# Kernel optimization log

Measured on AMD Instinct MI355X. Metric: run time of the kernel, lower is better.

## Reference

```python
"""Hybrid decoder layer (one layer, full-sequence causal pass).

x (BATCH, SEQ, D_MODEL) -> y (BATCH, SEQ, D_MODEL)

x = x + 1/2 * SwiGLU_1(RMSNorm(x))                       # macaron half-step FFN
h = RMSNorm(x)
one combined input projection h @ w_in -> columns for
  [FoX q | FoX k | FoX v | FoX forget logits | DSA q | DSA k | DSA v |
   indexer q | indexer k | indexer head weights | gate A | gate B]
branch A: forgetting attention (QK-norm, cumulative log-forget bias), 128-query blocks
branch B: DSA sparse attention (indexer top-k, gathered keys, shared MQA k/v head,
          QK-norm, T5 relative-position bias)
merged = sigmoid(gate A) * (o_A @ w_branch_a) + sigmoid(gate B) * (o_B @ w_branch_b)
x = x + merged @ w_out
x = x + 1/2 * SwiGLU_2(RMSNorm(x))                       # macaron half-step FFN
"""
import math
import jax, jax.numpy as jnp
from jax import lax

D_MODEL = 1024
BATCH = 16
SEQ = 2048
DEPTH = 1

HEAD_DIM = 64
N_HEADS_FOX = 8
N_HEADS_DSA = 8
N_IDX_HEADS = 8
IDX_DIM = 64
TOPK_MAX = 256
Q_BLOCK = 128
N_BUCKETS = 32
MAX_DISTANCE = 128
D_FF = 2816
EPS = 1e-6
NEG_INF = -1e30

FOX_W = N_HEADS_FOX * HEAD_DIM
DSA_W = N_HEADS_DSA * HEAD_DIM
IDX_Q_W = N_IDX_HEADS * IDX_DIM
IN_SPLITS = (FOX_W, FOX_W, FOX_W, N_HEADS_FOX,
             DSA_W, HEAD_DIM, HEAD_DIM,
             IDX_Q_W, IDX_DIM, N_IDX_HEADS,
             D_MODEL, D_MODEL)
IN_WIDTH = 3 * FOX_W + N_HEADS_FOX + DSA_W + 2 * HEAD_DIM + IDX_Q_W + IDX_DIM + N_IDX_HEADS + 2 * D_MODEL


def rms_norm(x, g):
    xf = x.astype(jnp.float32)
    y = xf * lax.rsqrt(jnp.mean(xf * xf, axis=-1, keepdims=True) + EPS)
    return (y * g.astype(jnp.float32)).astype(x.dtype)


def swiglu_ffn(x, g, w_gate, w_up, w_down):
    h = rms_norm(x, g)
    return (jax.nn.silu(h @ w_gate) * (h @ w_up)) @ w_down


def t5_causal_bucket(rel):
    """rel = t - s >= 0 (int32) -> bucket id in [0, N_BUCKETS)."""
    max_exact = N_BUCKETS // 2
    relf = jnp.maximum(rel, 1).astype(jnp.float32)
    large = max_exact + (jnp.log(relf / max_exact) / math.log(MAX_DISTANCE / max_exact)
                         * (N_BUCKETS - max_exact)).astype(jnp.int32)
    large = jnp.minimum(large, N_BUCKETS - 1)
    return jnp.where(rel < max_exact, rel, large)


def split_columns(z):
    outs, off = [], 0
    for w in IN_SPLITS:
        outs.append(z[..., off:off + w])
        off += w
    return outs


def fox_attention(q, k, v, log_f):
    """Forgetting attention. q,k,v: (B,S,H,Dh); log_f: (B,S,H) float32.
    logit[t,s] = q_t.k_s/sqrt(Dh) + sum_{s<j<=t} log f_j, causal."""
    S = q.shape[1]
    cum = jnp.cumsum(log_f, axis=1).transpose(0, 2, 1)
    scale = HEAD_DIM ** -0.5
    outs = []
    for start in range(0, S, Q_BLOCK):
        end = start + Q_BLOCK
        logits = jnp.einsum('bqhd,bkhd->bhqk', q[:, start:end], k[:, :end]).astype(jnp.float32) * scale
        logits = logits + cum[:, :, start:end, None] - cum[:, :, None, :end]
        qpos = jnp.arange(start, end)[:, None]
        kpos = jnp.arange(end)[None, :]
        logits = jnp.where(kpos <= qpos, logits, NEG_INF)
        p = jax.nn.softmax(logits, axis=-1).astype(v.dtype)
        outs.append(jnp.einsum('bhqk,bkhd->bqhd', p, v[:, :end]))
    return jnp.concatenate(outs, axis=1)


def dsa_attention(q, k, v, q_idx, k_idx, w_idx, rel_bias):
    """DSA sparse attention. q: (B,S,H,Dh); k,v: (B,S,Dh) shared head;
    q_idx: (B,S,Hi,Di); k_idx: (B,S,Di); w_idx: (B,S,Hi); rel_bias: (N_BUCKETS,H).
    I[t,s] = sum_h w[t,h] relu(q_idx[t,h].k_idx[s]); keep top-k causal keys, gather them."""
    S = q.shape[1]
    topk = min(TOPK_MAX, S // 4)
    scale = HEAD_DIM ** -0.5
    idx_scale = IDX_DIM ** -0.5
    w = w_idx.astype(jnp.float32) * (N_IDX_HEADS ** -0.5)
    gather = jax.vmap(lambda arr, ind: arr[ind])
    outs = []
    for start in range(0, S, Q_BLOCK):
        end = start + Q_BLOCK
        n_keys = min(S, max(end, topk))
        qpos = jnp.arange(start, end)
        kpos = jnp.arange(n_keys)
        causal = kpos[None, :] <= qpos[:, None]
        s_idx = jax.nn.relu(jnp.einsum('bqhd,bkd->bqhk', q_idx[:, start:end],
                                       k_idx[:, :n_keys]).astype(jnp.float32) * idx_scale)
        score = jnp.einsum('bqhk,bqh->bqk', s_idx, w[:, start:end])
        score = jnp.where(causal[None], score, NEG_INF)
        _, sel = lax.top_k(score, topk)
        valid = sel <= qpos[None, :, None]
        k_sel = gather(k, sel)
        v_sel = gather(v, sel)
        logits = jnp.einsum('bqhd,bqkd->bhqk', q[:, start:end], k_sel).astype(jnp.float32) * scale
        bucket = t5_causal_bucket(jnp.maximum(qpos[None, :, None] - sel, 0))
        bias = rel_bias.astype(jnp.float32)[bucket]
        logits = logits + bias.transpose(0, 3, 1, 2)
        logits = jnp.where(valid[:, None], logits, NEG_INF)
        p = jax.nn.softmax(logits, axis=-1).astype(v.dtype)
        outs.append(jnp.einsum('bhqk,bqkd->bqhd', p, v_sel))
    return jnp.concatenate(outs, axis=1)


def setup_inputs(seed: int = 0) -> dict:
    key = jax.random.key(seed)
    ks = jax.random.split(key, 24)
    f32 = jnp.float32

    def dense(k, fan_in, fan_out):
        return jax.random.normal(k, (fan_in, fan_out), f32) * fan_in ** -0.5

    def gain(k, n):
        return 1.0 + 0.02 * jax.random.normal(k, (n,), f32)

    return {
        "x": jax.random.normal(ks[0], (BATCH, SEQ, D_MODEL), f32),
        "ffn1_norm": gain(ks[1], D_MODEL),
        "ffn1_w_gate": dense(ks[2], D_MODEL, D_FF),
        "ffn1_w_up": dense(ks[3], D_MODEL, D_FF),
        "ffn1_w_down": dense(ks[4], D_FF, D_MODEL),
        "mix_norm": gain(ks[5], D_MODEL),
        "w_in": dense(ks[6], D_MODEL, IN_WIDTH),
        "b_forget": 1.0 + 0.1 * jax.random.normal(ks[7], (N_HEADS_FOX,), f32),
        "fox_q_norm": gain(ks[8], HEAD_DIM),
        "fox_k_norm": gain(ks[9], HEAD_DIM),
        "dsa_q_norm": gain(ks[10], HEAD_DIM),
        "dsa_k_norm": gain(ks[11], HEAD_DIM),
        "rel_bias": 0.5 * jax.random.normal(ks[12], (N_BUCKETS, N_HEADS_DSA), f32),
        "w_branch_a": dense(ks[13], FOX_W, D_MODEL),
        "w_branch_b": dense(ks[14], DSA_W, D_MODEL),
        "w_out": dense(ks[15], D_MODEL, D_MODEL),
        "ffn2_norm": gain(ks[16], D_MODEL),
        "ffn2_w_gate": dense(ks[17], D_MODEL, D_FF),
        "ffn2_w_up": dense(ks[18], D_MODEL, D_FF),
        "ffn2_w_down": dense(ks[19], D_FF, D_MODEL),
    }


def reference(x, ffn1_norm, ffn1_w_gate, ffn1_w_up, ffn1_w_down, mix_norm, w_in, b_forget,
              fox_q_norm, fox_k_norm, dsa_q_norm, dsa_k_norm, rel_bias,
              w_branch_a, w_branch_b, w_out, ffn2_norm, ffn2_w_gate, ffn2_w_up, ffn2_w_down):
    B, S, _ = x.shape
    for _layer in range(DEPTH):
        x = x + 0.5 * swiglu_ffn(x, ffn1_norm, ffn1_w_gate, ffn1_w_up, ffn1_w_down)

        h = rms_norm(x, mix_norm)
        (fq, fk, fv, ff, dq, dk, dv, iq, ik, iw, ga, gb) = split_columns(h @ w_in)

        fq = rms_norm(fq.reshape(B, S, N_HEADS_FOX, HEAD_DIM), fox_q_norm)
        fk = rms_norm(fk.reshape(B, S, N_HEADS_FOX, HEAD_DIM), fox_k_norm)
        fv = fv.reshape(B, S, N_HEADS_FOX, HEAD_DIM)
        log_f = jax.nn.log_sigmoid((ff + b_forget).astype(jnp.float32))
        o_a = fox_attention(fq, fk, fv, log_f).reshape(B, S, FOX_W)

        dq = rms_norm(dq.reshape(B, S, N_HEADS_DSA, HEAD_DIM), dsa_q_norm)
        dk = rms_norm(dk, dsa_k_norm)
        iq = iq.reshape(B, S, N_IDX_HEADS, IDX_DIM)
        o_b = dsa_attention(dq, dk, dv, iq, ik, iw, rel_bias).reshape(B, S, DSA_W)

        merged = jax.nn.sigmoid(ga) * (o_a @ w_branch_a) + jax.nn.sigmoid(gb) * (o_b @ w_branch_b)
        x = x + merged @ w_out

        x = x + 0.5 * swiglu_ffn(x, ffn2_norm, ffn2_w_gate, ffn2_w_up, ffn2_w_down)
    return x
```

## Files before the change

### kernel.hip

```cpp
#include <hip/hip_runtime.h>
#include <hip/hip_bf16.h>
#include <cstdio>
#include <cstdint>

#ifndef MK_N_LAUNCHES
#define MK_N_LAUNCHES 1
#endif
#ifndef MK_STOP_AFTER
#define MK_STOP_AFTER 99
#endif

constexpr int BATCH = 16, SEQ = 2048, DM = 1024, TOK = BATCH * SEQ;
constexpr int DFF = 2816, NGU = 2 * DFF;
constexpr int NIN = 4864, IN_W = 4816;
constexpr int NHEAD = 8, HD = 64, HW = NHEAD * HD;
constexpr int TOPK = 256;
constexpr float EPS = 1e-6f;
constexpr float LOG2E = 1.4426950408889634f;
constexpr float C2 = 0.125f * LOG2E;
constexpr float NEGBIG = -1e30f;

namespace pg8 {
#define PG8_LAS __attribute__((address_space(3)))
typedef unsigned short bf16_t;
typedef short bf16x8 __attribute__((ext_vector_type(8)));
typedef float f32x4 __attribute__((ext_vector_type(4)));
typedef unsigned u32x4 __attribute__((ext_vector_type(4)));
typedef unsigned u32x2 __attribute__((ext_vector_type(2)));
constexpr int BM = 256, BK = 64, HALF = 128, HTB = HALF * BK * 2  , STAGE_BYTES = 8 * HTB, NXCD = 8, WGM = 4;

__host__ __device__ __forceinline__ int lds_byte(int r, int c) { const int st = (r >> 4) * 2 + (c >> 5), rr = r & 15, cc = c & 31, ob = rr * 64 + cc * 2; return st * 1024 + (ob ^ (((ob >> 9) & 1) << 5)); }
__host__ __device__ __forceinline__ void stage_rc(int b, int& R, int& C) { const int st = b / 1024, sb = b % 1024, swz = sb ^ (((sb >> 9) & 1) << 5); R = (st >> 1) * 16 + swz / 64; C = (st & 1) * 32 + (swz % 64) / 2; }
__host__ __device__ __forceinline__ int perm32(int rho) { const int n = rho >> 4, i = rho & 15; return 8 * (i >> 2) + 4 * n + (i & 3); }

struct Unit { int pm, pn, sel, par; };
struct Gemm { const bf16_t* A; const bf16_t* Bt; int M, N, K; const bf16_t* A2; const bf16_t* Bt2; };

struct StaticOrder {
    int nM, nN, nwg, G, c;
    __host__ __device__ void init(int M, int N, int G_, int c_) { nM = M / BM; nN = N / BM; nwg = nM * nN; G = G_; c = c_; }
    __host__ __device__ bool next(int i, Unit& u) const {
        const long L = (long)i * G + c; if (L >= nwg) return false;
        int wgid = (int)L; { const int q = nwg / NXCD, r = nwg % NXCD, xcd = wgid % NXCD, off = wgid / NXCD; wgid = (xcd < r ? xcd * (q + 1) : r * (q + 1) + (xcd - r) * q) + off; }
        const int nig = WGM * nN, gid = wgid / nig, fm = gid * WGM, gsz = (nM - fm) < WGM ? (nM - fm) : WGM;
        u.pm = fm + ((wgid % nig) % gsz); u.pn = (wgid % nig) / gsz; u.sel = 0; return true;
    }
    __device__ __forceinline__ void a_ready(const Unit&) const {}
    __device__ __forceinline__ void done(const Unit&) const {}
};
struct PairOrder {
    StaticOrder so;
    __host__ __device__ bool next(int i, Unit& u) const { if (!so.next(i >> 1, u)) return false; u.sel = i & 1; return true; }
    __device__ __forceinline__ void a_ready(const Unit&) const {}
    __device__ __forceinline__ void done(const Unit&) const {}
};

__device__ __forceinline__ unsigned cvt_pk_bf16(float lo, float hi) { unsigned r; asm volatile("v_cvt_pk_bf16_f32 %0, %1, %2" : "=v"(r) : "v"(lo), "v"(hi)); return r; }
__device__ __forceinline__ u32x4 pack8(const f32x4 a, const f32x4 b) { u32x4 w; w.x = cvt_pk_bf16(a[0], a[1]); w.y = cvt_pk_bf16(a[2], a[3]); w.z = cvt_pk_bf16(b[0], b[1]); w.w = cvt_pk_bf16(b[2], b[3]); return w; }
__device__ __forceinline__ float bf_lo(unsigned w) { return __uint_as_float(w << 16); }
__device__ __forceinline__ float bf_hi(unsigned w) { return __uint_as_float(w & 0xffff0000u); }
constexpr int BF_LDS = 131072 + 512  , RSTD_LDS = 131072 + 1024, GAIN_LDS = RSTD_LDS + 2048;
constexpr int RSTAT_S = GAIN_LDS + 1024;
__device__ __forceinline__ void rowstat_dma(const float* ss, int pm, PG8_LAS unsigned char* lds, int wid, int lane) {
    const char* g = (const char*)(ss + (size_t)pm * BM * 16) + wid * 1024 + lane * 16;
#pragma unroll
    for (int i = 0; i < 2; ++i) __builtin_amdgcn_global_load_lds((const unsigned*)(g + i * 8192), (PG8_LAS unsigned*)(lds + RSTAT_S + wid * 1024 + i * 8192), 16, 0, 0);
}
__device__ __forceinline__ void rowstat_fold(PG8_LAS unsigned char* lds, int par, int tid) {
    const PG8_LAS f32x4* p = (const PG8_LAS f32x4*)(lds + RSTAT_S + (tid >> 1) * 64 + (tid & 1) * 32); const f32x4 a = p[0], b = p[1];
    float t = ((a[0] + a[1]) + (a[2] + a[3])) + ((b[0] + b[1]) + (b[2] + b[3]));
    t += __shfl_xor(t, 1);
    if ((tid & 1) == 0) *(PG8_LAS float*)(lds + RSTD_LDS + par * 1024 + 4 * (tid >> 1)) = __builtin_amdgcn_rsqf(t * (1.0f / 1024.0f) + 1e-6f);
}
__device__ __forceinline__ float rstd_lds(const PG8_LAS unsigned char* lds, int par, int rit) { return *(const PG8_LAS float*)(lds + RSTD_LDS + par * 1024 + 4 * rit); }
__device__ __forceinline__ float rstd_of(const float* p, int fq) { const f32x4 a = *(const f32x4*)(p + 4 * fq); float ss = (a[0] + a[1]) + (a[2] + a[3]);
    ss += __shfl_xor(ss, 16); ss += __shfl_xor(ss, 32);
    return __builtin_amdgcn_rsqf(ss * (1.0f / 1024.0f) + 1e-6f); }
__device__ __forceinline__ float sigmoid_f(float v) { return __builtin_amdgcn_rcpf(1.0f + __builtin_amdgcn_exp2f(-1.4426950408889634f * v)); }

template <bool NORMED> struct EpiGateUp {
    static constexpr bool PERM = true, AFTER_DRAIN = false, CHAIN = false, ROWSTAT = !NORMED;
    bf16_t* H; const float* ss; PG8_LAS unsigned char* lds;
    __device__ __forceinline__ void operator()(const f32x4 (&acc)[2][2][4][2], const Unit& u, int wr, int wc, int fr, int fq) const {
        const int row0 = u.pm * BM + wr * 64 + fr, col0 = u.pn * HALF + wc * 32 + 8 * fq;
#pragma unroll
        for (int ai = 0; ai < 2; ++ai)
#pragma unroll
            for (int m = 0; m < 4; ++m) { const int row = row0 + ai * HALF + m * 16; const float rs = NORMED ? 1.0f : rstd_lds(lds, u.par, wr * 64 + fr + ai * HALF + m * 16);
                f32x4 hv[2];
#pragma unroll
                for (int n = 0; n < 2; ++n) { const f32x4 g = acc[ai][0][m][n] * rs, up = acc[ai][1][m][n] * rs;
                    const f32x4 a = g * (-1.4426950408889634f); f32x4 ex;
#pragma unroll
                    for (int e = 0; e < 4; ++e) ex[e] = __builtin_amdgcn_exp2f(a[e]);
                    const f32x4 dn = ex + 1.0f; f32x4 rc;
#pragma unroll
                    for (int e = 0; e < 4; ++e) rc[e] = __builtin_amdgcn_rcpf(dn[e]);
                    hv[n] = (g * up) * rc; }
                __builtin_nontemporal_store(pack8(hv[0], hv[1]), (u32x4*)(H + (size_t)row * 2816 + col0)); }
    }
};
template <bool BASE_B, bool WRITE_B, bool WRITE_F, int SCALE2> struct EpiRes {
    static constexpr bool PERM = true, AFTER_DRAIN = false, CHAIN = false, ROWSTAT = false;
    const float* basef; float* outf; bf16_t* XB; float* ssn;
    __device__ __forceinline__ void operator()(const f32x4 (&acc)[2][2][4][2], const Unit& u, int wr, int wc, int fr, int fq) const {
        const int row0 = u.pm * BM + wr * 64 + fr, col0 = u.pn * BM + wc * 32 + 8 * fq; constexpr float scale = 0.5f * SCALE2;
        u32x4 bw[2][4][2]; f32x4 bf0[2][4][2], bf1[2][4][2];
#define EPIRES_LOAD(ai) do { _Pragma("unroll") for (int m = 0; m < 4; ++m) _Pragma("unroll") for (int bj = 0; bj < 2; ++bj) { const size_t off = (size_t)(row0 + (ai) * HALF + m * 16) * 1024 + col0 + bj * HALF; \
            if (BASE_B) bw[ai][m][bj] = *(const u32x4*)(XB + off); else { bf0[ai][m][bj] = *(const f32x4*)(basef + off); bf1[ai][m][bj] = *(const f32x4*)(basef + off + 4); } } } while (0)
#define EPIRES_COMP(ai) do { _Pragma("unroll") for (int m = 0; m < 4; ++m) { float sq = 0.f; \
            _Pragma("unroll") for (int bj = 0; bj < 2; ++bj) { f32x4 b0, b1; \
                if (BASE_B) { const u32x4 w_ = bw[ai][m][bj]; b0 = (f32x4){bf_lo(w_.x), bf_hi(w_.x), bf_lo(w_.y), bf_hi(w_.y)}; b1 = (f32x4){bf_lo(w_.z), bf_hi(w_.z), bf_lo(w_.w), bf_hi(w_.w)}; } \
                else { b0 = bf0[ai][m][bj]; b1 = bf1[ai][m][bj]; } \
                const f32x4 o0 = b0 + acc[ai][bj][m][0] * scale, o1 = b1 + acc[ai][bj][m][1] * scale; ov0[m][bj] = o0; ov1[m][bj] = o1; \
                if (WRITE_B) sq += (o0[0] * o0[0] + o0[1] * o0[1]) + (o0[2] * o0[2] + o0[3] * o0[3]) + (o1[0] * o1[0] + o1[1] * o1[1]) + (o1[2] * o1[2] + o1[3] * o1[3]); } \
            if (WRITE_B) { sq += __shfl_xor(sq, 16); sq += __shfl_xor(sq, 32); } sqv[m] = sq; } } while (0)
#define EPIRES_STORE(ai) do { _Pragma("unroll") for (int m = 0; m < 4; ++m) { const int row = row0 + (ai) * HALF + m * 16; \
            _Pragma("unroll") for (int bj = 0; bj < 2; ++bj) { const size_t off = (size_t)row * 1024 + col0 + bj * HALF; \
                if (WRITE_F) { __builtin_nontemporal_store(ov0[m][bj], (f32x4*)(outf + off)); __builtin_nontemporal_store(ov1[m][bj], (f32x4*)(outf + off + 4)); } \
                if (WRITE_B) *(u32x4*)(XB + off) = pack8(ov0[m][bj], ov1[m][bj]); } \
            if (WRITE_B) { if (fq == 0) ssn[(size_t)row * 16 + u.pn * 4 + wc] = sqv[m]; } } } while (0)
        f32x4 ov0[4][2], ov1[4][2]; float sqv[4];
        EPIRES_LOAD(0); __builtin_amdgcn_sched_barrier(0);
        if (BASE_B) { EPIRES_LOAD(1); __builtin_amdgcn_sched_barrier(0); }
        EPIRES_COMP(0); __builtin_amdgcn_sched_barrier(0);
        if (!BASE_B) { EPIRES_LOAD(1); __builtin_amdgcn_sched_barrier(0); }
        EPIRES_STORE(0); __builtin_amdgcn_sched_barrier(0);
        EPIRES_COMP(1); __builtin_amdgcn_sched_barrier(0);
        EPIRES_STORE(1);
#undef EPIRES_LOAD
#undef EPIRES_COMP
#undef EPIRES_STORE
    }
};
struct EpiBranch {
    static constexpr bool PERM = true, AFTER_DRAIN = false, CHAIN = true, ROWSTAT = false;
    const bf16_t* GA; const bf16_t* GB; bf16_t* MG;
    __device__ __forceinline__ void operator()(f32x4 (&acc)[2][2][4][2], const Unit& u, int wr, int wc, int fr, int fq) const {
        const int row0 = u.pm * BM + wr * 64 + fr, col0 = u.pn * BM + wc * 32 + 8 * fq; const bf16_t* G = u.sel ? GB : GA;
        u32x4 gwv[2][4][2];
#pragma unroll
        for (int ai = 0; ai < 2; ++ai)
#pragma unroll
            for (int m = 0; m < 4; ++m)
#pragma unroll
                for (int bj = 0; bj < 2; ++bj) gwv[ai][m][bj] = *(const u32x4*)(G + (size_t)(row0 + ai * HALF + m * 16) * 1024 + col0 + bj * HALF);
        __builtin_amdgcn_sched_barrier(0);
#pragma unroll
        for (int ai = 0; ai < 2; ++ai)
#pragma unroll
            for (int m = 0; m < 4; ++m) { const size_t off = (size_t)(row0 + ai * HALF + m * 16) * 1024 + col0;
#pragma unroll
                for (int bj = 0; bj < 2; ++bj) { const u32x4 gw = gwv[ai][m][bj];
                    f32x4 v0 = acc[ai][bj][m][0], v1 = acc[ai][bj][m][1];
                    v0[0] *= bf_lo(gw.x); v0[1] *= bf_hi(gw.x); v0[2] *= bf_lo(gw.y); v0[3] *= bf_hi(gw.y); v1[0] *= bf_lo(gw.z); v1[1] *= bf_hi(gw.z); v1[2] *= bf_lo(gw.w); v1[3] *= bf_hi(gw.w);
                    if (u.sel) *(u32x4*)(MG + off + bj * HALF) = pack8(v0, v1);
                    else { acc[ai][bj][m][0] = v0; acc[ai][bj][m][1] = v1; } } }
    }
};
struct EpiWin {
    static constexpr bool PERM = true, AFTER_DRAIN = false, CHAIN = false, ROWSTAT = true;
    const float* ss; bf16_t *FQ, *FK, *FV, *DQ, *DK, *DV, *IQ, *IK, *GA, *GB; float* LOGF2; float* IWS;
    const float* bforget; PG8_LAS unsigned char* lds;
    __device__ __forceinline__ void operator()(const f32x4 (&acc)[2][2][4][2], const Unit& u, int wr, int wc, int fr, int fq) const {
        const int g = u.pn * 4 + wc; const int row0 = u.pm * BM + wr * 64 + fr;
        if (g == 43) {
#pragma unroll
            for (int ai = 0; ai < 2; ++ai)
#pragma unroll
                for (int m = 0; m < 4; ++m) { const int row = row0 + ai * HALF + m * 16; const float rs = rstd_lds(lds, u.par, wr * 64 + fr + ai * HALF + m * 16);
                    const f32x4 v0 = acc[ai][0][m][0] * rs, v1 = acc[ai][0][m][1] * rs;
                    if (fq == 0) { const int b = row >> 11, s = row & 2047;
#pragma unroll
                        for (int e = 0; e < 8; ++e) { const float z = (e < 4 ? v0[e & 3] : v1[e & 3]) + *(const PG8_LAS float*)(lds + BF_LDS + 4 * e);
                            const float t = __builtin_amdgcn_exp2f(-__builtin_fabsf(z) * LOG2E);
                            LOGF2[(size_t)(b * 8 + e) * SEQ + s] = __builtin_fminf(z, 0.f) * LOG2E - __builtin_amdgcn_logf(1.0f + t); } }
                    else if (fq == 1) { const float sc = 0.35355339059327373f * 0.125f;
                        *(f32x4*)(IWS + (size_t)row * 8) = v0 * sc; *(f32x4*)(IWS + (size_t)row * 8 + 4) = v1 * sc; } }
            return;
        }
        if (g >= 44) {
            const int cbg = (g - 44) * 32 + 8 * fq;
#pragma unroll
            for (int ai = 0; ai < 2; ++ai)
#pragma unroll
                for (int m = 0; m < 4; ++m) { const int row = row0 + ai * HALF + m * 16; const float rs = rstd_lds(lds, u.par, wr * 64 + fr + ai * HALF + m * 16);
                    f32x4 rr[2], sb[2];
#pragma unroll
                    for (int n = 0; n < 2; ++n)
#pragma unroll
                        for (int e = 0; e < 4; ++e) { float za = acc[ai][0][m][n][e] * rs, zb = acc[ai][1][m][n][e] * rs;
                            za = __builtin_fminf(__builtin_fmaxf(za, -30.f), 30.f); zb = __builtin_fminf(__builtin_fmaxf(zb, -30.f), 30.f);
                            const float ea = __builtin_amdgcn_exp2f(-1.4426950408889634f * za), eb = __builtin_amdgcn_exp2f(-1.4426950408889634f * zb);
                            sb[n][e] = __builtin_amdgcn_rcpf(1.0f + eb); rr[n][e] = (1.0f + eb) * __builtin_amdgcn_rcpf(1.0f + ea); }
                    __builtin_nontemporal_store(pack8(rr[0], rr[1]), (u32x4*)(GA + (size_t)row * 1024 + cbg)); __builtin_nontemporal_store(pack8(sb[0], sb[1]), (u32x4*)(GB + (size_t)row * 1024 + cbg)); }
            return;
        }
        int mode; bf16_t* dst; int pitch, cb; int gain = 0; float osc = 1.f;
        if (g < 8)       { mode = 1; dst = FQ; pitch = 512; cb = g * 64; gain = 0; osc = C2; }
        else if (g < 16) { mode = 1; dst = FK; pitch = 512; cb = (g - 8) * 64; gain = 1; }
        else if (g < 24) { mode = 0; dst = FV; pitch = 512; cb = (g - 16) * 64; }
        else if (g < 32) { mode = 1; dst = DQ; pitch = 512; cb = (g - 24) * 64; gain = 2; osc = C2; }
        else if (g == 32) { mode = 1; dst = DK; pitch = 64; cb = 0; gain = 3; }
        else if (g == 33) { mode = 0; dst = DV; pitch = 64; cb = 0; }
        else if (g < 42) { mode = 0; dst = IQ; pitch = 512; cb = (g - 34) * 64; }
        else             { mode = 0; dst = IK; pitch = 64; cb = 0; }
        f32x4 gv[2][2];
#pragma unroll
        for (int bj = 0; bj < 2; ++bj)
#pragma unroll
            for (int n = 0; n < 2; ++n) gv[bj][n] = (mode == 1) ? *(const PG8_LAS f32x4*)(lds + GAIN_LDS + 4 * (gain * 64 + 32 * bj + 8 * fq + 4 * n)) : (f32x4){1.f, 1.f, 1.f, 1.f};
#pragma unroll
        for (int ai = 0; ai < 2; ++ai)
#pragma unroll
            for (int m = 0; m < 4; ++m) { const int row = row0 + ai * HALF + m * 16; const float rs = rstd_lds(lds, u.par, wr * 64 + fr + ai * HALF + m * 16);
                f32x4 v[2][2]; float sq = 0.f;
#pragma unroll
                for (int bj = 0; bj < 2; ++bj)
#pragma unroll
                    for (int n = 0; n < 2; ++n) { v[bj][n] = acc[ai][bj][m][n] * rs; const f32x4 t = v[bj][n]; sq += (t[0] * t[0] + t[1] * t[1]) + (t[2] * t[2] + t[3] * t[3]); }
                if (mode == 1) { sq += __shfl_xor(sq, 16); sq += __shfl_xor(sq, 32); const float r = __builtin_amdgcn_rsqf(sq * (1.0f / 64.0f) + 1e-6f) * osc;
#pragma unroll
                    for (int bj = 0; bj < 2; ++bj)
#pragma unroll
                        for (int n = 0; n < 2; ++n) v[bj][n] = v[bj][n] * r * gv[bj][n]; }
                bf16_t* rowp = dst + (size_t)row * pitch + cb + 8 * fq;
#pragma unroll
                for (int bj = 0; bj < 2; ++bj) *(u32x4*)(rowp + 32 * bj) = pack8(v[bj][0], v[bj][1]); }
    }
};

template <class Epi, class Sched, bool ALIGN_EPI = false, bool SP2 = false>
__device__ __forceinline__ void gemm_phase(PG8_LAS unsigned char* lds, const Gemm g, const Sched& S, const Epi& E, const int wid, const int lane) {
    const int tid = wid * 64 + lane, wr = wid >> 2, wc = wid & 3, fr = lane & 15, fq = lane >> 4;
    const int K = g.K, nt = K / BK;
    unsigned voffA[2], voffB[2];
#pragma unroll
    for (int i = 0; i < 2; ++i) { int R, C; stage_rc(tid * 16 + i * 8192, R, C); const int Rb = Epi::PERM ? ((R & ~31) + perm32(R & 31)) : R;
        voffA[i] = (unsigned)(R * K + C) * 2u; voffB[i] = (unsigned)(Rb * K + C) * 2u; }
    const size_t kstep = (size_t)(BK * 2);
    const size_t hstep = (size_t)HALF * K * 2;
    const size_t tstep = 2 * hstep;
    const unsigned ldsw = (unsigned)wid * 1024u;
    const int aoff = lds_byte(wr * 64 + fr, fq * 8), boff = lds_byte(wc * 32 + fr, fq * 8);
#define PG8_SA(b, h) (((b) * 2 + (h)) * HTB)
#define PG8_SB(b, h) ((4 + (b) * 2 + (h)) * HTB)
#define PG8_STAGE(bufoff, gbase, voff) do { _Pragma("unroll") for (int _i = 0; _i < 2; ++_i) \
        __builtin_amdgcn_global_load_lds((const unsigned*)((const char*)(gbase) + (voff)[_i]), (PG8_LAS unsigned*)(lds + (bufoff) + ldsw + _i * 8192), 16, 0, 0); } while (0)
#define PG8_LDA(dst, b, h) do { _Pragma("unroll") for (int m = 0; m < 4; ++m) _Pragma("unroll") for (int k = 0; k < 2; ++k) dst[m][k] = *(const PG8_LAS bf16x8*)(lds + PG8_SA(b, h) + aoff + m * 2048 + k * 1024); } while (0)
#define PG8_LDB(dst, b, h) do { _Pragma("unroll") for (int n = 0; n < 2; ++n) _Pragma("unroll") for (int k = 0; k < 2; ++k) dst[n][k] = *(const PG8_LAS bf16x8*)(lds + PG8_SB(b, h) + boff + n * 2048 + k * 1024); } while (0)
#define PG8_MMA(ai, bj, At, Bt) do { __builtin_amdgcn_s_setprio(1); _Pragma("unroll") for (int m = 0; m < 4; ++m) _Pragma("unroll") for (int n = 0; n < 2; ++n) _Pragma("unroll") for (int k = 0; k < 2; ++k) \
        acc[ai][bj][m][n] = __builtin_amdgcn_mfma_f32_16x16x32_bf16(Bt[n][k], At[m][k], acc[ai][bj][m][n], 0, 0, 0); __builtin_amdgcn_s_setprio(0); } while (0)
#define PG8_WAIT_V(n) asm volatile("s_waitcnt vmcnt(" #n ")" ::: "memory")
#define PG8_WAIT_L(n) asm volatile("s_waitcnt lgkmcnt(" #n ")" ::: "memory")
#define PG8_BAR __builtin_amdgcn_s_barrier()
#define PG8_SCHED __builtin_amdgcn_sched_barrier(0)
    Unit cur, nxt; int ui = 0;
    if (!S.next(0, cur)) return;
    f32x4 acc[2][2][4][2];
#pragma unroll
    for (int a = 0; a < 2; ++a)
#pragma unroll
        for (int b = 0; b < 2; ++b)
#pragma unroll
            for (int m = 0; m < 4; ++m)
#pragma unroll
                for (int n = 0; n < 2; ++n) acc[a][b][m][n] = (f32x4){0.f, 0.f, 0.f, 0.f};
    bf16x8 At[4][2], B0[2][2], B1[2][2];
    const char* cA = (const char*)(cur.sel ? g.A2 : g.A) + (size_t)cur.pm * tstep; const char* cB = (const char*)(cur.sel ? g.Bt2 : g.Bt) + (size_t)cur.pn * tstep;
    S.a_ready(cur);
    if constexpr (Epi::ROWSTAT) rowstat_dma(E.ss, cur.pm, lds, wid, lane);
    if constexpr (SP2) {
        PG8_STAGE(PG8_SB(0, 0), cB, voffB); PG8_STAGE(PG8_SB(0, 1), cB + hstep, voffB); PG8_STAGE(PG8_SA(0, 0), cA, voffA); PG8_STAGE(PG8_SA(0, 1), cA + hstep, voffA);
        if (wr == 1) PG8_BAR;
        PG8_WAIT_V(2); PG8_BAR;
        PG8_STAGE(PG8_SB(1, 0), cB + kstep, voffB); PG8_STAGE(PG8_SA(1, 0), cA + kstep, voffA); PG8_STAGE(PG8_SB(1, 1), cB + hstep + kstep, voffB);
        PG8_WAIT_V(6); PG8_BAR;
    } else {
        PG8_STAGE(PG8_SB(0, 0), cB, voffB); PG8_STAGE(PG8_SA(0, 0), cA, voffA); PG8_STAGE(PG8_SB(0, 1), cB + hstep, voffB); PG8_STAGE(PG8_SA(0, 1), cA + hstep, voffA);
        if (wr == 1) PG8_BAR;
        PG8_WAIT_V(4); PG8_BAR;
        PG8_STAGE(PG8_SB(1, 0), cB + kstep, voffB); PG8_STAGE(PG8_SA(1, 0), cA + kstep, voffA); PG8_STAGE(PG8_SB(1, 1), cB + hstep + kstep, voffB);
        PG8_WAIT_V(6); PG8_BAR;
    }
    if constexpr (Epi::ROWSTAT) rowstat_fold(lds, 0, tid);
    for (;;) {
        const bool has_next = S.next(ui + 1, nxt);
        const char* nA = has_next ? (const char*)(nxt.sel ? g.A2 : g.A) + (size_t)nxt.pm * tstep : cA; const char* nB = has_next ? (const char*)(nxt.sel ? g.Bt2 : g.Bt) + (size_t)nxt.pn * tstep : cB;
        for (int t = 0; t < nt; t += 2) {
            const bool last = (t == nt - 2);
            const char* a1 = cA + (size_t)(t + 1) * kstep;
            const char* a2 = last ? nA : cA + (size_t)(t + 2) * kstep; const char* b2 = last ? nB : cB + (size_t)(t + 2) * kstep;
            const char* a3 = a2 + kstep; const char* b3 = b2 + kstep;
            if (last && has_next) { S.a_ready(nxt); if constexpr (Epi::ROWSTAT) rowstat_dma(E.ss, nxt.pm, lds, wid, lane); }
            if constexpr (SP2) {
            PG8_LDB(B0, 0, 0); PG8_LDB(B1, 0, 1); PG8_SCHED; PG8_LDA(At, 0, 0); PG8_STAGE(PG8_SA(1, 1), a1 + hstep, voffA);
            PG8_WAIT_V(8); PG8_WAIT_L(0); PG8_BAR; PG8_MMA(0, 0, At, B0); PG8_MMA(0, 1, At, B1); PG8_BAR; PG8_SCHED;
            PG8_LDA(At, 0, 1); PG8_STAGE(PG8_SB(0, 0), b2, voffB); PG8_STAGE(PG8_SB(0, 1), b2 + hstep, voffB); PG8_STAGE(PG8_SA(0, 0), a2, voffA);
            PG8_WAIT_V(8); PG8_WAIT_L(0); PG8_BAR; PG8_MMA(1, 0, At, B0); PG8_MMA(1, 1, At, B1); PG8_BAR; PG8_SCHED;
            PG8_LDB(B0, 1, 0); PG8_LDB(B1, 1, 1); PG8_SCHED; PG8_LDA(At, 1, 0); PG8_STAGE(PG8_SA(0, 1), a2 + hstep, voffA);
            PG8_WAIT_V(8); PG8_WAIT_L(0); PG8_BAR; PG8_MMA(0, 0, At, B0); PG8_MMA(0, 1, At, B1); PG8_BAR; PG8_SCHED;
            PG8_LDA(At, 1, 1); PG8_STAGE(PG8_SB(1, 0), b3, voffB); PG8_STAGE(PG8_SB(1, 1), b3 + hstep, voffB); PG8_STAGE(PG8_SA(1, 0), a3, voffA);
            PG8_WAIT_V(8); PG8_WAIT_L(0); PG8_BAR; PG8_MMA(1, 0, At, B0); PG8_MMA(1, 1, At, B1); PG8_BAR; PG8_SCHED;
            } else {
            PG8_LDB(B0, 0, 0); PG8_SCHED; PG8_LDA(At, 0, 0); PG8_STAGE(PG8_SA(1, 1), a1 + hstep, voffA);
            PG8_WAIT_L(8); PG8_BAR; PG8_WAIT_L(0); PG8_MMA(0, 0, At, B0); PG8_BAR; PG8_SCHED;
            PG8_LDB(B1, 0, 1); PG8_STAGE(PG8_SB(0, 0), b2, voffB);
            PG8_BAR; PG8_WAIT_L(0); PG8_MMA(0, 1, At, B1); PG8_BAR;
            PG8_LDA(At, 0, 1); PG8_STAGE(PG8_SA(0, 0), a2, voffA);
            PG8_BAR; PG8_WAIT_L(0); PG8_MMA(1, 0, At, B0); PG8_BAR; PG8_SCHED;
            PG8_STAGE(PG8_SB(0, 1), b2 + hstep, voffB);
            PG8_WAIT_V(6); PG8_BAR; PG8_MMA(1, 1, At, B1); PG8_BAR;
            PG8_LDB(B0, 1, 0); PG8_SCHED; PG8_LDA(At, 1, 0); PG8_STAGE(PG8_SA(0, 1), a2 + hstep, voffA);
            PG8_WAIT_L(8); PG8_BAR; PG8_WAIT_L(0); PG8_MMA(0, 0, At, B0); PG8_BAR; PG8_SCHED;
            PG8_LDB(B1, 1, 1); PG8_STAGE(PG8_SB(1, 0), b3, voffB);
            PG8_BAR; PG8_WAIT_L(0); PG8_MMA(0, 1, At, B1); PG8_BAR;
            PG8_LDA(At, 1, 1); PG8_STAGE(PG8_SA(1, 0), a3, voffA);
            PG8_BAR; PG8_WAIT_L(0); PG8_MMA(1, 0, At, B0); PG8_BAR; PG8_SCHED;
            PG8_STAGE(PG8_SB(1, 1), b3 + hstep, voffB);
            PG8_WAIT_V(6); PG8_BAR; PG8_MMA(1, 1, At, B1); PG8_BAR;
            }
        }
        if constexpr (ALIGN_EPI) { if (wr == 0) PG8_BAR; }
        cur.par = ui & 1;
        if constexpr (!Epi::AFTER_DRAIN) { E(acc, cur, wr, wc, fr, fq); S.done(cur); }
        if (!has_next) break;
        if constexpr (Epi::ROWSTAT) rowstat_fold(lds, (ui + 1) & 1, tid);
        if (!(Epi::CHAIN && cur.sel == 0)) {
#pragma unroll
        for (int a = 0; a < 2; ++a)
#pragma unroll
            for (int b = 0; b < 2; ++b)
#pragma unroll
                for (int m = 0; m < 4; ++m)
#pragma unroll
                    for (int n = 0; n < 2; ++n) acc[a][b][m][n] = (f32x4){0.f, 0.f, 0.f, 0.f};
        }
        cur = nxt; cA = nA; cB = nB; ++ui;
        if constexpr (ALIGN_EPI) { if (wr == 1) PG8_BAR; }
    }
    PG8_WAIT_V(0);
    if constexpr (!ALIGN_EPI) { if (wr == 0) PG8_BAR; }
    PG8_BAR;
    if constexpr (Epi::AFTER_DRAIN) { E.fused(acc, cur, wr, wc, fr, fq, lds, wid, lane); S.done(cur); }
#undef PG8_SA
#undef PG8_SB
#undef PG8_STAGE
#undef PG8_LDA
#undef PG8_LDB
#undef PG8_MMA
#undef PG8_WAIT_V
#undef PG8_WAIT_L
#undef PG8_BAR
#undef PG8_SCHED
}
}

constexpr int NWAVES = 8, NTHREADS = NWAVES * 64;
constexpr int NPHASE = 10;
constexpr int N_LAUNCHES = MK_N_LAUNCHES;
constexpr size_t MiB = 1u << 20, KiB = 1u << 10;
constexpr size_t WS_CTL = 0, CTL_ZERO_BYTES = 64 * KiB;
constexpr size_t WS_WGU1 = 1 * MiB, WS_WD1 = 12 * MiB, WS_WIN = 17 * MiB + 512 * KiB, WS_WA = 27 * MiB, WS_WB = 28 * MiB, WS_WOUT = 29 * MiB, WS_WGU2 = 31 * MiB, WS_WD2 = 42 * MiB;
constexpr size_t WS_XB = 48 * MiB;
constexpr size_t WS_SS = 488 * MiB;
constexpr size_t WS_LOGF = 112 * MiB + 512 * KiB, WS_CUM = 113 * MiB + 512 * KiB, WS_IW = 114 * MiB + 512 * KiB;
constexpr size_t WS_SEL = 116 * MiB;
constexpr size_t WS_FQ = 124 * MiB, WS_DQ = 156 * MiB, WS_FK = 188 * MiB, WS_FV = 220 * MiB, WS_IQ = 252 * MiB, WS_DK = 284 * MiB, WS_DV = 288 * MiB, WS_IK = 292 * MiB, WS_GA = 296 * MiB, WS_GB = 360 * MiB;
constexpr size_t WS_H = 124 * MiB;
constexpr size_t WS_MG = 424 * MiB, WS_END = 494 * MiB;
static_assert(WS_H + (size_t)TOK * DFF * 2 <= WS_MG && WS_GB + (size_t)TOK * DM * 2 <= WS_MG && WS_XB + (size_t)TOK * DM * 2 <= WS_LOGF && WS_SS + (size_t)3 * TOK * 64 <= WS_END, "ws map");
constexpr int CW_BAR = 4096;
constexpr int RING_BYTES = 131072, LDSCTL_OFF = RING_BYTES, MISC_OFF = LDSCTL_OFF + 320, LDS_BYTES = 155648;

#define GAS __attribute__((address_space(1)))
#define LAS __attribute__((address_space(3)))
typedef unsigned short bf16;
typedef unsigned v4u __attribute__((ext_vector_type(4)));
typedef unsigned v2u __attribute__((ext_vector_type(2)));
typedef float f32x4 __attribute__((ext_vector_type(4)));
typedef float f32x16 __attribute__((ext_vector_type(16)));
typedef short bf16x8 __attribute__((ext_vector_type(8)));
typedef short s16x4 __attribute__((ext_vector_type(4)));
typedef GAS unsigned gu32;
#define RLX_AGENT __ATOMIC_RELAXED, __HIP_MEMORY_SCOPE_AGENT
#define LDS_WAIT() asm volatile("s_waitcnt lgkmcnt(0)" ::: "memory")
#define VM_WAIT() asm volatile("s_waitcnt vmcnt(0)" ::: "memory")
__device__ __forceinline__ unsigned pkbf(float lo, float hi) { return pg8::cvt_pk_bf16(lo, hi); }

#define XB_TMO      128
#define XB_XCNT(j)  (256  + 64 * (j))
#define XB_XSUB(j)  (1280 + 64 * (j))
#define XB_XGEN(j)  (2304 + 64 * (j))
#define XB_TOP      3328
#define XB_TOPGEN   3392
#define XCD_BAR_WORDS 3456
#define XB_SPIN_CAP (1u << 20)
__device__ __forceinline__ unsigned xb_ld(unsigned* p)              { return __hip_atomic_load(p, __ATOMIC_RELAXED, __HIP_MEMORY_SCOPE_AGENT); }
__device__ __forceinline__ unsigned xb_add(unsigned* p, unsigned v) { return __hip_atomic_fetch_add(p, v, __ATOMIC_RELAXED, __HIP_MEMORY_SCOPE_AGENT); }
__device__ __forceinline__ unsigned xb_xcc_id() { return (unsigned)__builtin_amdgcn_s_getreg((3 << 11) | 20) & 0xFu; }
#define XB_SPIN(cond, bar) do { unsigned _sp = 0; while (cond) { __builtin_amdgcn_s_sleep(1); \
    if ((++_sp & 255u) == 0u) { if (xb_ld(&(bar)[XB_TMO])) break; if (_sp > XB_SPIN_CAP) { atomicAdd(&(bar)[XB_TMO], 1u); break; } } } } while (0)
__device__ __forceinline__ int fresh_lane() { int l; asm volatile("v_mbcnt_lo_u32_b32 %0, -1, 0\n\tv_mbcnt_hi_u32_b32 %0, -1, %0" : "=v"(l)); return l; }
struct XcdBarrier { unsigned* bar; unsigned x; volatile LAS unsigned* st; };
__device__ __forceinline__ XcdBarrier xcd_barrier_post(unsigned* bar, volatile LAS unsigned* st, bool t0) {
    XcdBarrier b; b.bar = bar; b.x = xb_xcc_id(); b.st = st;
    if (t0) (void)xb_add(&bar[XB_XCNT(b.x)], 1u);
    return b;
}
__device__ __forceinline__ void xcd_barrier_complete(unsigned* bar, unsigned x, unsigned& nloc, unsigned& nx) {
    const unsigned G = gridDim.x * gridDim.y * gridDim.z;
    unsigned sum, cnt, mine, sp = 0u;
    for (;;) {
        sum = 0u; cnt = 0u; mine = 0u;
#pragma unroll
        for (unsigned j = 0; j < 16; ++j) { const unsigned c = xb_ld(&bar[XB_XCNT(j)]); sum += c; cnt += (c > 0u) ? 1u : 0u; mine = (j == x) ? c : mine; }
        if (sum == G) break;
        __builtin_amdgcn_s_sleep(1);
        if ((++sp & 255u) == 0u) { if (xb_ld(&bar[XB_TMO])) break; if (sp > XB_SPIN_CAP) { atomicAdd(&bar[XB_TMO], 1u); break; } }
    }
    nloc = mine > 0u ? mine : 1u; nx = cnt > 0u ? cnt : 1u;
}
__device__ __forceinline__ void xcd_barrier(const XcdBarrier& b, bool t0) {
    asm volatile("s_waitcnt vmcnt(0)" ::: "memory");
    __syncthreads();
    if (t0) {
        unsigned* bar = b.bar;
        __builtin_amdgcn_s_waitcnt(0);
        unsigned nloc = b.st[0], nx = b.st[1];
        if (nloc == 0u) { xcd_barrier_complete(bar, b.x, nloc, nx); b.st[0] = nloc; b.st[1] = nx; }
        const unsigned old = xb_add(&bar[XB_XSUB(b.x)], 1u);
        const unsigned gen = old / nloc;
        if (old + 1u == (gen + 1u) * nloc) {
            __builtin_amdgcn_fence(__ATOMIC_RELEASE, "agent");
            asm volatile("s_waitcnt vmcnt(0)" ::: "memory");
            const unsigned og = xb_add(&bar[XB_TOP], 1u);
            const unsigned tg = og / nx;
            if (og + 1u == (tg + 1u) * nx) xb_add(&bar[XB_TOPGEN], 1u);
            else XB_SPIN(xb_ld(&bar[XB_TOPGEN]) == tg, bar);
            __builtin_amdgcn_fence(__ATOMIC_ACQUIRE, "agent");
            xb_add(&bar[XB_XGEN(b.x)], 1u);
            asm volatile("s_waitcnt vmcnt(0)" ::: "memory");
        } else {
            XB_SPIN(xb_ld(&bar[XB_XGEN(b.x)]) == gen, bar);
            __builtin_amdgcn_fence(__ATOMIC_ACQUIRE, "agent");
            asm volatile("s_waitcnt vmcnt(0)" ::: "memory");
        }
    }
    __syncthreads();
}

__device__ __forceinline__ float wave_sum(float v) {
#pragma unroll
    for (int o = 1; o < 64; o <<= 1) v += __shfl_xor(v, o);
    return v;
}
struct MapIdent { __device__ __forceinline__ int operator()(int c) const { return c; } };
struct MapGU { int up; __device__ __forceinline__ int operator()(int c) const { return (c >> 7) * 256 + up * 128 + (c & 127); } };
struct MapWin { __device__ __forceinline__ int operator()(int c) const {
    int g, d;
    if (c < 1536) { g = c >> 6; d = c & 63; }
    else if (c < 1544) { g = 43; d = c - 1536; }
    else if (c < 2056) { const int e = c - 1544; g = 24 + (e >> 6); d = e & 63; }
    else if (c < 2184) { const int e = c - 2056; g = 32 + (e >> 6); d = e & 63; }
    else if (c < 2696) { const int e = c - 2184; g = 34 + (e >> 6); d = e & 63; }
    else if (c < 2760) { g = 42; d = c - 2696; }
    else if (c < 2768) { g = 43; d = 8 + (c - 2760); }
    else if (c < 3792) { const int e = c - 2768; g = 44 + (e >> 5); d = e & 31; }
    else { const int e = c - 3792; g = 44 + (e >> 5); d = 32 + (e & 31); }
    return (g >> 2) * 256 + (d >> 5) * 128 + (g & 3) * 32 + (d & 31); } };
template <class Map>
__device__ __forceinline__ void p0_transpose_item(const float* W, int K, int N, const float* gain, bf16* WT, const Map map, LAS float* scr, int item, int lane) {
    const int nblk = (N + 31) / 32, kb = item / nblk, nb = item % nblk, k0 = 64 * kb, n0 = 32 * nb;
    const int c4 = (lane & 7) * 4, nc = n0 + c4; const bool ok = nc < N;
#pragma unroll
    for (int i = 0; i < 8; ++i) { const int kk = 8 * i + (lane >> 3);
        const f32x4 v = ok ? __builtin_nontemporal_load((const f32x4*)(W + (size_t)(k0 + kk) * N + nc)) : (f32x4){0.f, 0.f, 0.f, 0.f};
        LAS float* sp = scr + kk * 33 + c4; sp[0] = v[0]; sp[1] = v[1]; sp[2] = v[2]; sp[3] = v[3]; }
    LDS_WAIT(); asm volatile("" ::: "memory");
    const int c = lane & 7;
    f32x4 g0 = (f32x4){1.f, 1.f, 1.f, 1.f}, g1 = g0;
    if (gain) { g0 = *(const f32x4*)(gain + k0 + 8 * c); g1 = *(const f32x4*)(gain + k0 + 8 * c + 4); }
#pragma unroll
    for (int j = 0; j < 4; ++j) { const int n = (lane >> 3) + 8 * j; const LAS float* s = scr + (8 * c) * 33 + n;
        if (n0 + n < N) { v4u o; o.x = pkbf(s[0 * 33] * g0[0], s[1 * 33] * g0[1]); o.y = pkbf(s[2 * 33] * g0[2], s[3 * 33] * g0[3]); o.z = pkbf(s[4 * 33] * g1[0], s[5 * 33] * g1[1]); o.w = pkbf(s[6 * 33] * g1[2], s[7 * 33] * g1[3]);
            *(GAS v4u*)(WT + (size_t)map(n0 + n) * K + k0 + 8 * c) = o; } }
    LDS_WAIT(); asm volatile("" ::: "memory");
}
struct P0Args { const float *x, *n1, *wg1, *wu1, *wd1, *nm, *win, *wa, *wb, *wout, *n2, *wg2, *wu2, *wd2; bf16 *Wgu1, *Wd1, *Win, *Wa, *Wb, *Wout, *Wgu2, *Wd2, *XB; float* SS; };
__device__ __forceinline__ void p0_prologue(const P0Args& a, LAS unsigned char* lds, int vcu, int G, int wave, int lane) {
    LAS float* scr = (LAS float*)(lds + wave * 16384);
    const int gw = vcu * NWAVES + wave, NGW = G * NWAVES;
    constexpr int I_GU = (DM / 64) * (DFF / 32), I_D = (DFF / 64) * (DM / 32), I_IN = (DM / 64) * ((IN_W + 31) / 32), I_BR = (HW / 64) * (DM / 32), I_O = (DM / 64) * (DM / 32);
    constexpr int NITEMS = 6 * I_GU + I_IN + 2 * I_BR + I_O;
    static_assert(I_GU == I_D, "items");
    for (int it = gw; it < NITEMS; it += NGW) {
        int r = it;
        if (r < I_GU) { p0_transpose_item(a.wg1, DM, DFF, a.n1, a.Wgu1, MapGU{0}, scr, r, lane); continue; } r -= I_GU;
        if (r < I_GU) { p0_transpose_item(a.wu1, DM, DFF, a.n1, a.Wgu1, MapGU{1}, scr, r, lane); continue; } r -= I_GU;
        if (r < I_D)  { p0_transpose_item(a.wd1, DFF, DM, nullptr, a.Wd1, MapIdent{}, scr, r, lane); continue; } r -= I_D;
        if (r < I_GU) { p0_transpose_item(a.wg2, DM, DFF, a.n2, a.Wgu2, MapGU{0}, scr, r, lane); continue; } r -= I_GU;
        if (r < I_GU) { p0_transpose_item(a.wu2, DM, DFF, a.n2, a.Wgu2, MapGU{1}, scr, r, lane); continue; } r -= I_GU;
        if (r < I_D)  { p0_transpose_item(a.wd2, DFF, DM, nullptr, a.Wd2, MapIdent{}, scr, r, lane); continue; } r -= I_D;
        if (r < I_IN) { p0_transpose_item(a.win, DM, IN_W, a.nm, a.Win, MapWin{}, scr, r, lane); continue; } r -= I_IN;
        if (r < I_BR) { p0_transpose_item(a.wa, HW, DM, nullptr, a.Wa, MapIdent{}, scr, r, lane); continue; } r -= I_BR;
        if (r < I_BR) { p0_transpose_item(a.wb, HW, DM, nullptr, a.Wb, MapIdent{}, scr, r, lane); continue; } r -= I_BR;
        p0_transpose_item(a.wout, DM, DM, nullptr, a.Wout, MapIdent{}, scr, r, lane);
    }
    for (int i = gw; i < 48; i += NGW) { const int d = 16 + i, row = 10 * 256 + (d >> 5) * 128 + 96 + (d & 31);
        GAS v4u* p = (GAS v4u*)(a.Win + (size_t)row * DM) + lane; p[0] = (v4u){0u, 0u, 0u, 0u}; p[64] = (v4u){0u, 0u, 0u, 0u}; }
    for (int m = gw; m < TOK; m += NGW) {
        const GAS f32x4* xr = (const GAS f32x4*)(a.x + (size_t)m * DM) + lane; f32x4 v[4]; float s = 0.f;
#pragma unroll
        for (int j = 0; j < 4; ++j) { v[j] = __builtin_nontemporal_load(xr + 64 * j); s += (v[j].x * v[j].x + v[j].y * v[j].y) + (v[j].z * v[j].z + v[j].w * v[j].w); }
        s = wave_sum(s);
        const float rs = __builtin_amdgcn_rsqf(s * (1.0f / 1024.0f) + 1e-6f);
        GAS v2u* o8 = (GAS v2u*)(a.XB + (size_t)m * DM) + lane;
#pragma unroll
        for (int j = 0; j < 4; ++j) o8[64 * j] = (v2u){pkbf(v[j].x * rs, v[j].y * rs), pkbf(v[j].z * rs, v[j].w * rs)};
    }
}

__device__ __forceinline__ int crow(int r, int hi) { return (r & 3) + 8 * (r >> 2) + 4 * hi; }
__device__ __forceinline__ unsigned f2ord(float f) { const unsigned b = __float_as_uint(f); return (b & 0x80000000u) ? ~b : (b | 0x80000000u); }
#define MFMA32(a, b, c) __builtin_amdgcn_mfma_f32_32x32x16_bf16(a, b, c, 0, 0, 0)

__device__ __forceinline__ void cumsum_unit(LAS unsigned char* lds, const float* src, LAS float* dst, int tid, int wave, int lane) {
    asm volatile("" : "+v"(tid), "+v"(lane));
    LAS float* wsum = (LAS float*)lds;
    f32x4 v = *(const f32x4*)(src + 4 * tid);
    v.y += v.x; v.z += v.y; v.w += v.z;
    float t = v.w;
#pragma unroll
    for (int o = 1; o < 64; o <<= 1) { const float n = __shfl_up(t, o); if (lane >= o) t += n; }
    if (lane == 63) wsum[wave] = t;
    __syncthreads();
    float base = t - v.w;
    for (int w = 0; w < wave; ++w) base += wsum[w];
    *(LAS f32x4*)(dst + 4 * tid) = (f32x4){v.x + base, v.y + base, v.z + base, v.w + base};
    LDS_WAIT(); __syncthreads();
}

__device__ __forceinline__ void cnt4(unsigned& c0, unsigned& c1, unsigned& c2, unsigned& c3, unsigned a, unsigned b, unsigned c, unsigned d, unsigned C) {
    unsigned long long m0, m1, m2, m3;
    asm volatile("v_cmp_ge_u32_e64 %4, %8, %12\n\tv_cmp_ge_u32_e64 %5, %9, %12\n\tv_cmp_ge_u32_e64 %6, %10, %12\n\tv_cmp_ge_u32_e64 %7, %11, %12\n\t"
                 "v_addc_co_u32_e64 %0, vcc, 0, %0, %4\n\tv_addc_co_u32_e64 %1, vcc, 0, %1, %5\n\tv_addc_co_u32_e64 %2, vcc, 0, %2, %6\n\tv_addc_co_u32_e64 %3, vcc, 0, %3, %7"
                 : "+v"(c0), "+v"(c1), "+v"(c2), "+v"(c3), "=&s"(m0), "=&s"(m1), "=&s"(m2), "=&s"(m3) : "v"(a), "v"(b), "v"(c), "v"(d), "v"(C) : "vcc");
}
constexpr int IX_QI = 0, IX_HIST = 0  , IX_RED = 36864 - 4096, IX_GT = 36864, IX_EQ = IX_GT + 32 * 65 * 4, IX_NEED = IX_EQ + 32 * 65 * 4, IX_WQ = IX_NEED + 256, IX_RES = IX_WQ + 1024, IX_END = IX_RES + 512, IX_U = 57344  ;
static_assert(IX_END <= IX_U && IX_U + 65536 <= 122880, "indexer LDS map (the attention tables sit above it)");
static_assert(32 * 257 * 4 <= IX_RED + 4096, "histograms fit below the mask words");
__device__ __forceinline__ void idx_unit(LAS unsigned char* lds, int b, int qt, const bf16* IQ, const bf16* IK, const float* IWS, unsigned* SEL, int tid, int w, int lane) {
    asm volatile("" : "+v"(tid), "+v"(lane));
    const int r32 = lane & 31, hi = lane >> 5;
    const int q0 = qt * 32, nkt = qt + 1; const size_t rowq = (size_t)b * SEQ + q0;
    LAS unsigned* red = (LAS unsigned*)(lds + IX_RED); LAS unsigned* GT = (LAS unsigned*)(lds + IX_GT); LAS unsigned* EQm = (LAS unsigned*)(lds + IX_EQ); LAS unsigned* NEED = (LAS unsigned*)(lds + IX_NEED);
    const float wv_ = (tid < 256) ? IWS[rowq * 8 + tid] : 0.f;
    const char* kbase = (const char*)(IK + (size_t)b * SEQ * 64);
    unsigned koff = (unsigned)((w * 32 + r32) * 128 + hi * 16);
    bf16x8 kf0[4];
    if (w < nkt) {
#pragma unroll
        for (int ks = 0; ks < 4; ++ks) kf0[ks] = *(const bf16x8*)(kbase + koff + ks * 32); }
    { v4u qv[4];
#pragma unroll
      for (int i = 0; i < 4; ++i) { const int idx = tid + 512 * i, c = 2 * (idx >> 6) + ((idx >> 5) & 1), r = idx & 31; qv[i] = *(const GAS v4u*)(IQ + (rowq + r) * 512 + c * 8); }
      __builtin_amdgcn_sched_barrier(0);
#pragma unroll
      for (int i = 0; i < 4; ++i) { const int idx = tid + 512 * i, c = 2 * (idx >> 6) + ((idx >> 5) & 1), r = idx & 31; *(LAS v4u*)(lds + IX_QI + c * 512 + r * 16) = qv[i]; } }
    LAS float* wql = (LAS float*)(lds + IX_WQ);
    if (tid < 256) wql[(tid & 7) * 32 + (tid >> 3)] = wv_;
    if (tid < 32) { LAS unsigned* RESi = (LAS unsigned*)(lds + IX_RES); RESi[tid * 4 + 0] = 0u; RESi[tid * 4 + 1] = (unsigned)TOPK; RESi[tid * 4 + 2] = 0u; }
    LDS_WAIT(); __syncthreads();
    unsigned u[6][16];
    LAS unsigned char* uw = lds + IX_U + w * 8192 + lane * 16;
    const LAS unsigned char* qb = lds + IX_QI + hi * 512 + r32 * 16;
    {
    bf16x8 kf[2][4];
#pragma unroll
    for (int ks = 0; ks < 4; ++ks) kf[0][ks] = kf0[ks];
    bf16x8 qa[4], qc[4]; float wa, wc;
#define IDX_QREAD(dst, wdst, h_) do { _Pragma("unroll") for (int ks = 0; ks < 4; ++ks) dst[ks] = *(const LAS bf16x8*)(qb + ((h_) * 4 + ks) * 1024); wdst = wql[(h_) * 32 + r32]; } while (0)
#define IDX_HEAD(src, wsrc) do { f32x16 acc = f32x16{}; _Pragma("unroll") for (int ks = 0; ks < 4; ++ks) acc = MFMA32(kf[j & 1][ks], src[ks], acc); \
        _Pragma("unroll") for (int r = 0; r < 16; ++r) { int xi = __float_as_int(acc[r]); xi = xi > 0 ? xi : 0; sc[r] = __builtin_fmaf(wsrc, __int_as_float(xi), sc[r]); } } while (0)
    IDX_QREAD(qa, wa, 0);
#pragma unroll
    for (int j = 0; j < 8; ++j) {
        const int kt = w + 8 * j;
        if (kt < nkt) {
            f32x16 sc = f32x16{};
#pragma unroll 1
            for (int h = 0; h < 8; h += 2) {
                IDX_QREAD(qc, wc, h + 1); __builtin_amdgcn_sched_barrier(0);
                IDX_HEAD(qa, wa); __builtin_amdgcn_sched_barrier(0);
                if (h == 0 && j < 7 && kt + 8 < nkt) { asm volatile("" : "+v"(koff)); const char* kp = kbase + koff + (j + 1) * 32768;
#pragma unroll
                    for (int ks = 0; ks < 4; ++ks) kf[(j + 1) & 1][ks] = *(const bf16x8*)(kp + ks * 32); }
                __builtin_amdgcn_sched_barrier(0);
                IDX_QREAD(qa, wa, (h + 2) & 7); __builtin_amdgcn_sched_barrier(0);
                IDX_HEAD(qc, wc); __builtin_amdgcn_sched_barrier(0);
            }
            const bool diag = (kt == qt);
            unsigned o[16];
#pragma unroll
            for (int r = 0; r < 16; ++r) { o[r] = f2ord(sc[r]); if (diag && crow(r, hi) > r32) o[r] = 0u; }
            if (j < 6) {
#pragma unroll
                for (int r = 0; r < 16; ++r) u[j < 6 ? j : 0][r] = o[r];
            } else {
#pragma unroll
                for (int r4 = 0; r4 < 4; ++r4) *(LAS v4u*)(uw + (j - 6) * 4096 + r4 * 1024) = (v4u){o[4 * r4], o[4 * r4 + 1], o[4 * r4 + 2], o[4 * r4 + 3]};
            }
        } else if (j < 6) {
#pragma unroll
            for (int r = 0; r < 16; ++r) u[j < 6 ? j : 0][r] = 0u;
        }
    }
#undef IDX_QREAD
#undef IDX_HEAD
    }
#define IDX_UKEYS(j_, uk) unsigned uk[16]; if ((j_) < 6) { _Pragma("unroll") for (int r = 0; r < 16; ++r) uk[r] = u[(j_) < 6 ? (j_) : 0][r]; } else { _Pragma("unroll") for (int r4 = 0; r4 < 4; ++r4) { const v4u t_ = *(const LAS v4u*)(uw + ((j_) - 6) * 4096 + r4 * 1024); uk[4 * r4] = t_.x; uk[4 * r4 + 1] = t_.y; uk[4 * r4 + 2] = t_.z; uk[4 * r4 + 3] = t_.w; } }
    const unsigned nvalid = (unsigned)(q0 + r32 + 1);
    LAS unsigned* HIST = (LAS unsigned*)(lds + IX_HIST); LAS unsigned* RES = (LAS unsigned*)(lds + IX_RES);
    unsigned tp = 0u, rank = (unsigned)TOPK, cnteq = 0u;
    const bool anysel = __any(nvalid > (unsigned)TOPK);
    if (anysel) {
        __syncthreads();
#pragma unroll 1
        for (int ps = 0; ps < 4; ++ps) {
            const int sft = 24 - 8 * ps;
            for (int i = tid; i < 32 * 257; i += NTHREADS) HIST[i] = 0u;
            LDS_WAIT(); __syncthreads();
            { const unsigned pf = tp >> sft; LAS unsigned* hq = HIST + r32 * 257;
#pragma unroll
              for (int j = 0; j < 8; ++j) if (w + 8 * j < nkt) { IDX_UKEYS(j, uk)
#pragma unroll
                  for (int r = 0; r < 16; ++r) { unsigned d = (uk[r] >> sft) - pf; d = d < 256u ? d : 256u; (void)__hip_atomic_fetch_add(hq + d, 1u, __ATOMIC_RELAXED, __HIP_MEMORY_SCOPE_WORKGROUP); } } }
            LDS_WAIT(); __syncthreads();
            {
              const int g = lane >> 4, i16 = lane & 15, q = 4 * w + g; const LAS unsigned* hq = HIST + q * 257 + (240 - 16 * i16);
              unsigned hv[16], sl = 0u;
#pragma unroll
              for (int k = 0; k < 16; ++k) { hv[k] = hq[k]; sl += hv[k]; }
              unsigned inc = sl;
#pragma unroll
              for (int o = 1; o < 16; o <<= 1) { const unsigned n = (unsigned)__shfl_up((int)inc, o, 16); if (i16 >= o) inc += n; }
              const unsigned exc = inc - sl;
              const unsigned rk = RES[q * 4 + 1];
              if (exc < rk && rk <= inc) { unsigned above = exc, bsel = 0u, bcnt = 0u; bool found = false;
#pragma unroll
                  for (int k = 15; k >= 0; --k) { if (!found) { if (rk <= above + hv[k]) { found = true; bsel = (unsigned)(240 - 16 * i16 + k); bcnt = hv[k]; } else above += hv[k]; } }
                  RES[q * 4 + 0] = RES[q * 4 + 0] | (bsel << sft); RES[q * 4 + 1] = rk - above; RES[q * 4 + 2] = bcnt; } }
            LDS_WAIT(); __syncthreads();
            tp = RES[r32 * 4 + 0]; rank = RES[r32 * 4 + 1]; cnteq = RES[r32 * 4 + 2];
            if (__all(nvalid <= (unsigned)TOPK || rank == cnteq)) break;
        }
    }
    bool tie = (nvalid > (unsigned)TOPK) && (rank != cnteq); bool done = !tie;
    const unsigned P = (nvalid > (unsigned)TOPK) ? tp : 1u;
    const unsigned need = tie ? rank : 0u;
    const bool anynd = __any(tie);
    const bool useeq = tie;
#pragma unroll
    for (int j = 0; j < 8; ++j) { const int kt = w + 8 * j;
        if (kt < nkt) { unsigned gtw = 0u, eqw = 0u; IDX_UKEYS(j, uk)
#pragma unroll
            for (int r = 0; r < 16; ++r) { const int cb = (r & 3) + 8 * (r >> 2); const unsigned v = uk[r];
                const bool sg = done ? (v >= P) : (v > P); const bool se = useeq && (v == P);
                gtw |= (sg ? 1u : 0u) << cb; eqw |= (se ? 1u : 0u) << cb; }
            gtw <<= 4 * hi; eqw <<= 4 * hi;
            gtw |= __shfl_xor(gtw, 32); eqw |= __shfl_xor(eqw, 32);
            if (lane < 32) { GT[r32 * 65 + kt] = gtw; EQm[r32 * 65 + kt] = eqw; } } }
    if (w == 0 && lane < 32) NEED[lane] = need;
    LDS_WAIT(); __syncthreads();
    if (anynd) {
        if (tid < 32) { unsigned rem = NEED[tid];
            for (int kt = 0; kt < nkt; ++kt) { unsigned e = EQm[tid * 65 + kt]; const unsigned c = (unsigned)__popc(e);
                if (c > rem) { while ((unsigned)__popc(e) > rem) e &= ~(0x80000000u >> __clz(e)); EQm[tid * 65 + kt] = e; }
                rem -= (unsigned)__popc(e); } }
        LDS_WAIT(); __syncthreads();
    }
}

constexpr int AT_KSLOT = 8448, AT_KCH = 1040;
constexpr int AT_K = 0, AT_V = 2 * AT_KSLOT, AT_M = AT_V + 16384, AT_CUM = AT_M + 8192, AT_WS = AT_CUM + 8192, AT_OST = AT_WS + 2048, AT_FLG = AT_OST + NWAVES * 4096, AT_SEL = AT_FLG + 64, AT_END = AT_SEL + 32 * 65 * 4;
constexpr int AT_LUT = 122880, LUTW = 240, AT_QKB = AT_LUT + 8 * LUTW * 4;
static_assert(AT_END <= AT_LUT && AT_QKB + 64 <= 131072, "attention LDS map");
constexpr float ATT_THR = 20.0f;
__device__ __forceinline__ int t5_bucket(int rel) {
    if (rel < 16) return rel;
    int b = 15;
    constexpr int th[16] = {16, 19, 21, 24, 27, 31, 35, 40, 46, 52, 59, 67, 77, 87, 99, 113};
#pragma unroll
    for (int i = 0; i < 16; ++i) b += (rel >= th[i]) ? 1 : 0;
    return b;
}
typedef short v4i16_t __attribute__((ext_vector_type(4)));
__device__ __forceinline__ s16x4 vtr(const LAS unsigned char* p) { return __builtin_bit_cast(s16x4, __builtin_amdgcn_ds_read_tr16_b64_v4i16((LAS v4i16_t*)p)); }
__device__ __forceinline__ float max3f(float a, float b, float c) { float r; asm("v_max3_f32 %0, %1, %2, %3" : "=v"(r) : "v"(a), "v"(b), "v"(c)); return r; }
__device__ __forceinline__ float rowmax32(const f32x16& p0, const f32x16& p1) {
    float a = max3f(p0[0], p0[1], p1[0]), c = max3f(p0[2], p0[3], p1[1]); a = max3f(a, p1[2], p1[3]);
#pragma unroll
    for (int r = 4; r < 16; r += 4) { a = max3f(a, p0[r], p0[r + 1]); c = max3f(c, p0[r + 2], p0[r + 3]); a = max3f(a, p1[r], p1[r + 1]); c = max3f(c, p1[r + 2], p1[r + 3]); }
    a = __builtin_fmaxf(a, c);
    return __builtin_fmaxf(a, __shfl_xor(a, 32));
}
template <bool SREF>
__device__ __forceinline__ void softmax_pv(f32x16& p0, f32x16& p1, float& mref, f32x16& lacc, f32x16 (&o)[2], LAS float* wsf, const LAS unsigned char* vslot, int lane, int r32, int hi) {
    if (!SREF) {
    asm volatile("s_nop 13" : "+v"(p0), "+v"(p1));
    const float rm = rowmax32(p0, p1);
    if (__any(rm > ATT_THR)) {
        const float dl = rm > 0.f ? rm : 0.f, f = __builtin_amdgcn_exp2f(-dl);
        mref += dl;
        if (hi == 0) wsf[r32] = f;
#pragma unroll
        for (int r = 0; r < 16; ++r) { p0[r] -= dl; p1[r] -= dl; }
        LDS_WAIT();
        const LAS float* wsf4 = wsf + 4 * hi;
#pragma unroll
        for (int r = 0; r < 16; ++r) { const float a = wsf4[(r & 3) + 8 * (r >> 2)]; o[0][r] *= a; o[1][r] *= a; lacc[r] *= a; }
    }
    }
    const LAS unsigned char* vp = vslot + ((lane >> 4) & 1) * 32 + (lane & 3) * 8 + (4 * hi + ((lane & 15) >> 2)) * 64;
    s16x4 vlo[8], vhh[8];
#pragma unroll
    for (int i = 0; i < 8; ++i) { vlo[i] = vtr(vp + (i >> 2) * 4096 + (i & 3) * 1024); vhh[i] = vtr(vp + (i >> 2) * 4096 + (i & 3) * 1024 + 512); }
    __builtin_amdgcn_sched_barrier(0);
#pragma unroll
    for (int r = 0; r < 16; ++r) { p0[r] = __builtin_amdgcn_exp2f(p0[r]); p1[r] = __builtin_amdgcn_exp2f(p1[r]); }
    v4u pw[4];
    pw[0] = (v4u){pkbf(p0[0], p0[1]), pkbf(p0[2], p0[3]), pkbf(p0[4], p0[5]), pkbf(p0[6], p0[7])};
    pw[1] = (v4u){pkbf(p0[8], p0[9]), pkbf(p0[10], p0[11]), pkbf(p0[12], p0[13]), pkbf(p0[14], p0[15])};
    pw[2] = (v4u){pkbf(p1[0], p1[1]), pkbf(p1[2], p1[3]), pkbf(p1[4], p1[5]), pkbf(p1[6], p1[7])};
    pw[3] = (v4u){pkbf(p1[8], p1[9]), pkbf(p1[10], p1[11]), pkbf(p1[12], p1[13]), pkbf(p1[14], p1[15])};
    __builtin_amdgcn_sched_barrier(0);
#pragma unroll
    for (int i = 0; i < 8; ++i) { const bf16x8 vf = (bf16x8){vlo[i][0], vlo[i][1], vlo[i][2], vlo[i][3], vhh[i][0], vhh[i][1], vhh[i][2], vhh[i][3]};
        o[i >> 2] = MFMA32(__builtin_bit_cast(bf16x8, pw[i & 3]), vf, o[i >> 2]); }
    const bf16x8 ones = (bf16x8){(short)0x3f80, (short)0x3f80, (short)0x3f80, (short)0x3f80, (short)0x3f80, (short)0x3f80, (short)0x3f80, (short)0x3f80};
#pragma unroll
    for (int i = 0; i < 4; ++i) lacc = MFMA32(__builtin_bit_cast(bf16x8, pw[i]), ones, lacc);
}
__device__ __forceinline__ void attn_store(const f32x16& lacc, const f32x16 (&o)[2], LAS float* wsf, LAS bf16* stg, bf16* Ow, int lane, int r32, int hi) {
    LAS bf16* stg4 = stg + (4 * hi) * 64 + r32;
#pragma unroll
    for (int r = 0; r < 16; ++r) { const int oc = (r & 3) + 8 * (r >> 2); const float rl = __builtin_amdgcn_rcpf(lacc[r]);
        const unsigned a = pkbf(o[0][r] * rl, 0.f), c = pkbf(o[1][r] * rl, 0.f);
        stg4[oc * 64] = (bf16)(a & 0xffffu); stg4[oc * 64 + 32] = (bf16)(c & 0xffffu); }
    LDS_WAIT();
#pragma unroll
    for (int i = 0; i < 4; ++i) { const int row = i * 8 + (lane >> 3), ch = lane & 7; const v4u v = *(const LAS v4u*)(stg + row * 64 + ch * 8); *(GAS v4u*)(Ow + (size_t)row * 512 + ch * 8) = v; }
}

template <bool SREF>
__device__ __forceinline__ void fox_unit(LAS unsigned char* lds, int b, int h, int qblk, const bf16* Q, const bf16* K, const bf16* V, bf16* O, const float* CUM2, int tid, int w, int lane) {
    asm volatile("" : "+v"(tid), "+v"(lane));
    constexpr int KP = 512;
    const int r32 = lane & 31, hi = lane >> 5;
    const int q0u = 256 * qblk, q0w = q0u + 32 * w, NT = 4 * (qblk + 1);
    const size_t rowb = (size_t)b * SEQ;
    const bf16* Kb = K + rowb * KP + h * 64; const bf16* Vb = V + rowb * KP + h * 64;
    LAS float* wsf = (LAS float*)(lds + AT_WS) + w * 64;
    LAS float* cums = (LAS float*)(lds + AT_CUM);
    const int kc = tid & 7, krow = tid >> 3; const bf16* ksrc = Kb + (size_t)krow * KP + kc * 8; const int kdst = AT_K + kc * AT_KCH + krow * 16;
    const int vrow = tid >> 3, vdh = (tid >> 2) & 1, vq4 = tid & 3; const bf16* vsrc = Vb + (size_t)vrow * KP + vdh * 32 + vq4 * 8; const int vdst = AT_V + vdh * 4096 + vrow * 64 + vq4 * 16;
    v4u kreg = *(const GAS v4u*)(ksrc + (size_t)(NT - 1) * 64 * KP), vreg = *(const GAS v4u*)(vsrc + (size_t)(NT - 1) * 64 * KP);
    v4u kreg2 = (v4u){0u, 0u, 0u, 0u}, vreg2 = kreg2;
    if (NT > 1) { kreg2 = *(const GAS v4u*)(ksrc + (size_t)(NT - 2) * 64 * KP); vreg2 = *(const GAS v4u*)(vsrc + (size_t)(NT - 2) * 64 * KP); }
    LAS unsigned* flg = (LAS unsigned*)(lds + AT_FLG);
    if (tid < 16) flg[tid] = 0u;
    const float qkb = *(const LAS float*)(lds + AT_QKB);
    bf16x8 qr[4];
    { const bf16* Qw = Q + (rowb + q0w + r32) * 512 + h * 64 + hi * 8;
#pragma unroll
      for (int d0 = 0; d0 < 4; ++d0) qr[d0] = *(const bf16x8*)(Qw + d0 * 16); }
    const float cq = cums[q0w + r32];
    *(LAS v4u*)(lds + kdst) = kreg; *(LAS v4u*)(lds + vdst) = vreg;
    float mref = -qkb; f32x16 l = f32x16{}; f32x16 o[2]; o[0] = f32x16{}; o[1] = f32x16{};
    bool wdone = false;
    LDS_WAIT(); __syncthreads();
    asm volatile("" : "+v"(qr[0]), "+v"(qr[1]), "+v"(qr[2]), "+v"(qr[3]));
    auto step = [&](const int it, v4u& kL, v4u& vL, const v4u& kW, const v4u& vW) __attribute__((always_inline)) -> bool {
        const int t = NT - 1 - it; const int slot = (it & 1) * 8192;
        if (t > 1) { kL = *(const GAS v4u*)(ksrc + (size_t)(t - 2) * 64 * KP); vL = *(const GAS v4u*)(vsrc + (size_t)(t - 2) * 64 * KP); }
        if ((64 * t <= q0w + 31) && !wdone) {
            f32x16 p0, p1; const float e0 = cq - mref;
            { const LAS float* ck = cums + 64 * t + 4 * hi;
#pragma unroll
              for (int g = 0; g < 4; ++g) { const f32x4 c0 = *(const LAS f32x4*)(ck + 8 * g), c1 = *(const LAS f32x4*)(ck + 32 + 8 * g);
#pragma unroll
                  for (int e = 0; e < 4; ++e) { p0[4 * g + e] = e0 - c0[e]; p1[4 * g + e] = e0 - c1[e]; } } }
            const LAS unsigned char* kb = lds + AT_K + (it & 1) * AT_KSLOT + hi * AT_KCH + r32 * 16;
            bf16x8 kfr[8];
#pragma unroll
            for (int d0 = 0; d0 < 4; ++d0) { kfr[2 * d0] = *(const LAS bf16x8*)(kb + d0 * (2 * AT_KCH)); kfr[2 * d0 + 1] = *(const LAS bf16x8*)(kb + d0 * (2 * AT_KCH) + 512); }
            __builtin_amdgcn_sched_barrier(0);
#pragma unroll
            for (int d0 = 0; d0 < 4; ++d0) { p0 = MFMA32(kfr[2 * d0], qr[d0], p0); p1 = MFMA32(kfr[2 * d0 + 1], qr[d0], p1); }
            if (64 * t + 63 > q0w) { const int qa = q0w + r32, kb0 = 64 * t + 4 * hi;
#pragma unroll
                for (int r = 0; r < 16; ++r) { const int kv = kb0 + (r & 3) + 8 * (r >> 2); if (kv > qa) p0[r] = NEGBIG; if (kv + 32 > qa) p1[r] = NEGBIG; } }
            softmax_pv<SREF>(p0, p1, mref, l, o, wsf, lds + AT_V + slot, lane, r32, hi);
        }
        if (t > 0) { const int ns = ((it + 1) & 1) * 8192, nk = ((it + 1) & 1) * AT_KSLOT; *(LAS v4u*)(lds + kdst + nk) = kW; *(LAS v4u*)(lds + vdst + ns) = vW; }
        if (!wdone && t > 0 && (64 * t <= q0w + 31)) { const float cend = cums[64 * t - 1]; wdone = __all((qkb + cq - cend - mref) < -150.0f); }
        if (lane == 0) flg[(it & 1) * 8 + w] = wdone ? 1u : 0u;
        LDS_WAIT(); __syncthreads();
        const LAS v4u* fp = (const LAS v4u*)(flg + (it & 1) * 8); const v4u f0 = fp[0], f1 = fp[1];
        return (f0.x & f0.y & f0.z & f0.w & f1.x & f1.y & f1.z & f1.w) != 0u;
    };
    for (int it = 0; it < NT; it += 2) {
        if (step(it, kreg, vreg, kreg2, vreg2)) break;
        if (it + 1 < NT) { if (step(it + 1, kreg2, vreg2, kreg, vreg)) break; }
    }
    attn_store(l, o, wsf, (LAS bf16*)(lds + AT_OST) + w * 2048, O + (rowb + q0w) * 512 + h * 64, lane, r32, hi);
    LDS_WAIT(); __syncthreads();
}

template <bool SREF>
__device__ __forceinline__ void dsa_unit(LAS unsigned char* lds, int b, int qt, const bf16* Q, const bf16* K, const bf16* V, bf16* O, const unsigned* SEL, int tid, int w, int lane) {
    asm volatile("" : "+v"(tid), "+v"(lane));
    constexpr int KP = 64;
    const int r32 = lane & 31, hi = lane >> 5;
    const int q0w = 32 * qt, NT = (qt + 2) >> 1;
    const size_t rowb = (size_t)b * SEQ;
    const bf16* Kb = K + rowb * KP; const bf16* Vb = V + rowb * KP;
    LAS float* wsf = (LAS float*)(lds + AT_WS) + w * 64;
    const LAS float* lut = (const LAS float*)(lds + AT_LUT) + w * LUTW + 64;
    const int kc = tid & 7, krow = tid >> 3; const bf16* ksrc = Kb + (size_t)krow * KP + kc * 8; const int kdst = AT_K + kc * AT_KCH + krow * 16;
    const int vrow = tid >> 3, vdh = (tid >> 2) & 1, vq4 = tid & 3; const bf16* vsrc = Vb + (size_t)vrow * KP + vdh * 32 + vq4 * 8; const int vdst = AT_V + vdh * 4096 + vrow * 64 + vq4 * 16;
    const int mf = tid >> 1, mpart = tid & 1, mhh = mf >> 7, mks = (mf >> 6) & 1, mL = mf & 63, mq = mL & 31, mhi = mL >> 5;
    const int msh = 8 * (2 * mks + mpart) + 4 * mhi; const int mdst = AT_M + ((mhh * 2 + mks) * 64 + mL) * 16 + mpart * 8;
    LAS unsigned* selc = (LAS unsigned*)(lds + AT_SEL);
    { const int sr = tid >> 4, sc = (tid & 15) * 4; const LAS unsigned* gtw = (const LAS unsigned*)(lds + IX_GT) + sr * 65 + sc; const LAS unsigned* eqw = (const LAS unsigned*)(lds + IX_EQ) + sr * 65 + sc;
      LAS unsigned* d = selc + sr * 65 + sc;
#pragma unroll
      for (int k = 0; k < 4; ++k) d[k] = (sc + k <= qt) ? (gtw[k] | eqw[k]) : 0u; }
    const LAS unsigned* mword = selc + mq * 65 + mhh;
    v4u kreg = *(const GAS v4u*)(ksrc + (size_t)(NT - 1) * 64 * KP), vreg = *(const GAS v4u*)(vsrc + (size_t)(NT - 1) * 64 * KP);
    v4u kreg2 = (v4u){0u, 0u, 0u, 0u}, vreg2 = kreg2;
    if (NT > 1) { kreg2 = *(const GAS v4u*)(ksrc + (size_t)(NT - 2) * 64 * KP); vreg2 = *(const GAS v4u*)(vsrc + (size_t)(NT - 2) * 64 * KP); }
    const float sb = *(const LAS float*)(lds + AT_QKB + 4);
    bf16x8 qr[4];
    { const bf16* Qw = Q + (rowb + q0w + r32) * 512 + w * 64 + hi * 8;
#pragma unroll
      for (int d0 = 0; d0 < 4; ++d0) qr[d0] = *(const bf16x8*)(Qw + d0 * 16); }
    bf16x8 idn[2];
    { const int e = r32 - 4 * hi; const bool val = (e >= 0) && ((e & 4) == 0); const int kss = e >> 4, js = (e & 3) + 4 * ((e >> 3) & 1);
      const unsigned one = val ? (0x3f80u << (16 * (js & 1))) : 0u; const int dw = js >> 1;
#pragma unroll
      for (int ks = 0; ks < 2; ++ks) { v4u f; f.x = (kss == ks && dw == 0) ? one : 0u; f.y = (kss == ks && dw == 1) ? one : 0u; f.z = (kss == ks && dw == 2) ? one : 0u; f.w = (kss == ks && dw == 3) ? one : 0u;
          idn[ks] = __builtin_bit_cast(bf16x8, f); } }
#define DSA_MWRITE(t_, slotoff) do { const unsigned nib_ = (mword[2 * (t_)] >> msh) & 0xfu; v2u mv_; \
        mv_.x = ((nib_ & 1u) ? 0u : 0xf14au) | ((nib_ & 2u) ? 0u : 0xf14a0000u); mv_.y = ((nib_ & 4u) ? 0u : 0xf14au) | ((nib_ & 8u) ? 0u : 0xf14a0000u); \
        *(LAS v2u*)(lds + mdst + (slotoff)) = mv_; } while (0)
    *(LAS v4u*)(lds + kdst) = kreg; *(LAS v4u*)(lds + vdst) = vreg;
    LDS_WAIT(); __syncthreads();
    DSA_MWRITE(NT - 1, 0);
    float mref = SREF ? 0.f : -sb; f32x16 l = f32x16{}; f32x16 o[2]; o[0] = f32x16{}; o[1] = f32x16{};
    f32x16 negm;
#pragma unroll
    for (int r = 0; r < 16; ++r) negm[r] = SREF ? 0.f : sb;
    LDS_WAIT(); __syncthreads();
    asm volatile("" : "+v"(qr[0]), "+v"(qr[1]), "+v"(qr[2]), "+v"(qr[3]));
    auto step = [&](const int it, v4u& kL, v4u& vL, const v4u& kW, const v4u& vW) __attribute__((always_inline)) {
        const int t = NT - 1 - it; const int slot = (it & 1) * 8192, mslot = (it & 1) * 4096;
        if (t > 1) { kL = *(const GAS v4u*)(ksrc + (size_t)(t - 2) * 64 * KP); vL = *(const GAS v4u*)(vsrc + (size_t)(t - 2) * 64 * KP); }
        {
            f32x16 p0, p1;
            const LAS unsigned char* kb = lds + AT_K + (it & 1) * AT_KSLOT + hi * AT_KCH + r32 * 16; const LAS unsigned char* mb = lds + AT_M + mslot + lane * 16;
            bf16x8 kfr[8], mfr[4];
#pragma unroll
            for (int d0 = 0; d0 < 4; ++d0) { kfr[2 * d0] = *(const LAS bf16x8*)(kb + d0 * (2 * AT_KCH)); kfr[2 * d0 + 1] = *(const LAS bf16x8*)(kb + d0 * (2 * AT_KCH) + 512); }
#pragma unroll
            for (int ks = 0; ks < 2; ++ks) { mfr[2 * ks] = *(const LAS bf16x8*)(mb + ks * 1024); mfr[2 * ks + 1] = *(const LAS bf16x8*)(mb + 2048 + ks * 1024); }
            __builtin_amdgcn_sched_barrier(0);
            p0 = MFMA32(kfr[0], qr[0], negm); p1 = MFMA32(kfr[1], qr[0], negm);
#pragma unroll
            for (int d0 = 1; d0 < 4; ++d0) { p0 = MFMA32(kfr[2 * d0], qr[d0], p0); p1 = MFMA32(kfr[2 * d0 + 1], qr[d0], p1); }
#pragma unroll
            for (int ks = 0; ks < 2; ++ks) { p0 = MFMA32(idn[ks], mfr[2 * ks], p0); p1 = MFMA32(idn[ks], mfr[2 * ks + 1], p1); }
            if (64 * t + 63 + 113 > q0w) {
                int rel0 = q0w + r32 - 64 * t - 4 * hi; rel0 = rel0 > 172 ? 172 : rel0;
                const LAS float* lb = lut + rel0;
#pragma unroll
                for (int r = 0; r < 16; ++r) { const int cr = (r & 3) + 8 * (r >> 2); p0[r] += lb[-cr]; p1[r] += lb[-cr - 32]; } }
            const float mold = mref;
            softmax_pv<SREF>(p0, p1, mref, l, o, wsf, lds + AT_V + slot, lane, r32, hi);
            if constexpr (!SREF) { if (mref != mold) {
#pragma unroll
                for (int r = 0; r < 16; ++r) negm[r] = -mref; } }
        }
        if (t > 0) { const int ns = ((it + 1) & 1) * 8192, nk = ((it + 1) & 1) * AT_KSLOT; *(LAS v4u*)(lds + kdst + nk) = kW; *(LAS v4u*)(lds + vdst + ns) = vW; DSA_MWRITE(t - 1, ((it + 1) & 1) * 4096); }
        LDS_WAIT(); __syncthreads();
    };
    for (int it = 0; it < NT; it += 2) {
        step(it, kreg, vreg, kreg2, vreg2);
        if (it + 1 < NT) step(it + 1, kreg2, vreg2, kreg, vreg);
    }
#undef DSA_MWRITE
    attn_store(l, o, wsf, (LAS bf16*)(lds + AT_OST) + w * 2048, O + (rowb + q0w) * 512 + w * 64, lane, r32, hi);
    LDS_WAIT(); __syncthreads();
}

struct Args { const float* in[20]; float* out; unsigned char* ws; int ph_lo, ph_hi, li, pad; };
__global__ void __launch_bounds__(NTHREADS, 2) hyb_fwd(Args args) {
    extern __shared__ __attribute__((aligned(16))) unsigned char lds_raw[];
    LAS unsigned char* lds = (LAS unsigned char*)lds_raw;
    volatile LAS unsigned* MISC = (volatile LAS unsigned*)(lds + MISC_OFF);
    const int wave = __builtin_amdgcn_readfirstlane((int)threadIdx.x >> 6);
#define TID_LANE const int lane = fresh_lane(), tid = wave * 64 + lane; (void)tid; (void)lane
    const int G = gridDim.x; const int bx = blockIdx.x; const int vcu = (G % 8 == 0) ? (bx % 8) * (G / 8) + bx / 8 : bx;
    unsigned char* ws = args.ws;
    gu32* ctl = (gu32*)(ws + WS_CTL);
    const float* x = args.in[0]; const float* n1 = args.in[1]; const float* wg1 = args.in[2]; const float* wu1 = args.in[3]; const float* wd1 = args.in[4];
    const float* nm = args.in[5]; const float* win = args.in[6]; const float* bforget = args.in[7]; const float* gfq = args.in[8]; const float* gfk = args.in[9];
    const float* gdq = args.in[10]; const float* gdk = args.in[11]; const float* relb = args.in[12]; const float* wa = args.in[13]; const float* wb = args.in[14];
    const float* wout = args.in[15]; const float* n2 = args.in[16]; const float* wg2 = args.in[17]; const float* wu2 = args.in[18]; const float* wd2 = args.in[19];
    float* out = args.out;
    bf16* Wgu1 = (bf16*)(ws + WS_WGU1); bf16* Wd1 = (bf16*)(ws + WS_WD1); bf16* Win = (bf16*)(ws + WS_WIN); bf16* Wa = (bf16*)(ws + WS_WA); bf16* Wb = (bf16*)(ws + WS_WB);
    bf16* Wout = (bf16*)(ws + WS_WOUT); bf16* Wgu2 = (bf16*)(ws + WS_WGU2); bf16* Wd2 = (bf16*)(ws + WS_WD2);
    bf16* XB = (bf16*)(ws + WS_XB); float* SS = (float*)(ws + WS_SS); float* LOGF2 = (float*)(ws + WS_LOGF); float* CUM2 = (float*)(ws + WS_CUM); float* IWS = (float*)(ws + WS_IW);
    unsigned* SEL = (unsigned*)(ws + WS_SEL);
    bf16* FQ = (bf16*)(ws + WS_FQ); bf16* DQ = (bf16*)(ws + WS_DQ); bf16* FK = (bf16*)(ws + WS_FK); bf16* FV = (bf16*)(ws + WS_FV); bf16* IQ = (bf16*)(ws + WS_IQ);
    bf16* DK = (bf16*)(ws + WS_DK); bf16* DV = (bf16*)(ws + WS_DV); bf16* IK = (bf16*)(ws + WS_IK); bf16* GA = (bf16*)(ws + WS_GA); bf16* GB = (bf16*)(ws + WS_GB);
    bf16* HB = (bf16*)(ws + WS_H); bf16* MG = (bf16*)(ws + WS_MG);

    { TID_LANE; for (int u = tid; u < (LDS_BYTES - LDSCTL_OFF) / 4; u += NTHREADS) ((LAS unsigned*)(lds + LDSCTL_OFF))[u] = 0u; }
    __syncthreads();
    XcdBarrier bar; bar.bar = (unsigned*)(ctl + CW_BAR); bar.x = 0; bar.st = nullptr;
    if (N_LAUNCHES == 1) bar = xcd_barrier_post((unsigned*)(ctl + CW_BAR), MISC + 8, wave == 0 && fresh_lane() == 0);
    const int lo = args.ph_lo, hi = args.ph_hi;
#ifndef PROBE_DUP
#define PROBE_DUP 0
#endif
#define REP(k) for (int rep_ = 0; rep_ < (((PROBE_DUP >> (k)) & 1) ? 2 : 1); ++rep_)
#define IN(k) (lo <= (k) && (k) < hi)
#define SEAM(k) do { if (IN(k) && IN((k) + 1)) xcd_barrier(bar, wave == 0 && fresh_lane() == 0); } while (0)

    const P0Args p0a{x, n1, wg1, wu1, wd1, nm, win, wa, wb, wout, n2, wg2, wu2, wd2, Wgu1, Wd1, Win, Wa, Wb, Wout, Wgu2, Wd2, XB, SS};
    if (IN(0)) { TID_LANE;
        REP(0) p0_prologue(p0a, lds, vcu, G, wave, lane);
        SEAM(0);
    }
    if (IN(1)) { TID_LANE;
        pg8::Gemm g{XB, Wgu1, TOK, NGU, DM, XB, Wgu1}; pg8::StaticOrder S; S.init(TOK, NGU, G, bx);
        pg8::EpiGateUp<true> E{HB, SS, lds};
        REP(1) pg8::gemm_phase<pg8::EpiGateUp<true>, pg8::StaticOrder, true, true>(lds, g, S, E, wave, lane);
        SEAM(1);
    }
    if (IN(2)) { TID_LANE;
        pg8::Gemm g{HB, Wd1, TOK, DM, DFF, HB, Wd1}; pg8::StaticOrder S; S.init(TOK, DM, G, bx);
        pg8::EpiRes<false, true, false, 1> E{x, nullptr, XB, SS + (size_t)TOK * 16};
        pg8::gemm_phase<pg8::EpiRes<false, true, false, 1>, pg8::StaticOrder, true, true>(lds, g, S, E, wave, lane);
        SEAM(2);
    }
    if (IN(3)) { TID_LANE;
        pg8::Gemm g{XB, Win, TOK, NIN, DM, XB, Win}; pg8::StaticOrder S; S.init(TOK, NIN, G, bx);
        if (tid < 256) { const float* gsrc = (tid < 64) ? gfq : (tid < 128) ? gfk : (tid < 192) ? gdq : gdk; *(LAS float*)(lds + pg8::GAIN_LDS + 4 * tid) = gsrc[tid & 63]; }
        if (tid < 8) *(LAS float*)(lds + pg8::BF_LDS + 4 * tid) = bforget[tid];
        pg8::EpiWin E{SS + (size_t)TOK * 16, FQ, FK, FV, DQ, DK, DV, IQ, IK, GA, GB, LOGF2, IWS, bforget, lds};
        REP(3) pg8::gemm_phase<pg8::EpiWin, pg8::StaticOrder, true, true>(lds, g, S, E, wave, lane);
        SEAM(3);
    }
    if (IN(4)) { TID_LANE;
        { LAS float* lut = (LAS float*)(lds + AT_LUT);
          for (int i = tid; i < 8 * LUTW; i += NTHREADS) { const int hh = i / LUTW; int rel = i - hh * LUTW - 64; rel = rel < 0 ? 0 : (rel > 127 ? 127 : rel); lut[i] = (relb[t5_bucket(rel) * 8 + hh] - relb[31 * 8 + hh]) * LOG2E; }
          if (wave == 0) { float mq = __builtin_fabsf(gfq[lane]), mk = __builtin_fabsf(gfk[lane]), dq = __builtin_fabsf(gdq[lane]), dk = __builtin_fabsf(gdk[lane]);
              float mb = 0.f;
#pragma unroll
              for (int i = 0; i < 4; ++i) { const int idx = lane + 64 * i; mb = __builtin_fmaxf(mb, __builtin_fabsf(relb[idx] - relb[31 * 8 + (idx & 7)])); }
#pragma unroll
              for (int o = 1; o < 64; o <<= 1) { mq = __builtin_fmaxf(mq, __shfl_xor(mq, o)); mk = __builtin_fmaxf(mk, __shfl_xor(mk, o)); dq = __builtin_fmaxf(dq, __shfl_xor(dq, o)); dk = __builtin_fmaxf(dk, __shfl_xor(dk, o)); mb = __builtin_fmaxf(mb, __shfl_xor(mb, o)); }
              if (lane == 0) { *(LAS float*)(lds + AT_QKB) = 64.0f * C2 * mq * mk * 1.02f;
                               *(LAS float*)(lds + AT_QKB + 4) = 64.0f * C2 * dq * dk * 1.02f + mb * LOG2E; } }
          LDS_WAIT(); __syncthreads(); }
        const bool sref = (2.0f * *(const LAS float*)(lds + AT_QKB) < 96.0f) && (2.0f * *(const LAS float*)(lds + AT_QKB + 4) < 96.0f);
        for (int it = vcu; it < 256; it += G) {
            { const int pr = it >> 1, b = pr >> 3, h = pr & 7, odd = it & 1;
              cumsum_unit(lds, LOGF2 + (size_t)pr * SEQ, (LAS float*)(lds + AT_CUM), tid, wave, lane);
#pragma unroll 1
              for (int i = 0; i < 4; ++i) { const int qb = odd ? ((i == 0) ? 1 : (i == 1) ? 6 : (i == 2) ? 3 : 4) : ((i == 0) ? 0 : (i == 1) ? 7 : (i == 2) ? 2 : 5);
                  if (sref) fox_unit<true>(lds, b, h, qb, FQ, FK, FV, FQ, CUM2, tid, wave, lane); else fox_unit<false>(lds, b, h, qb, FQ, FK, FV, FQ, CUM2, tid, wave, lane); } }
            { const int b = it >> 4, s = it & 15;
              constexpr unsigned QT4[16] = {0x002a1d3cu, 0x071e213fu, 0x021c2c39u, 0x031b2d3au, 0x011a2e3bu, 0x05182f38u, 0x061f243du, 0x0419283eu,
                                            0x0e162036u, 0x09172637u, 0x0a142734u, 0x08152932u, 0x0c122235u, 0x0d132333u, 0x0b102b30u, 0x0f112531u};
              unsigned qts = 0u;
#pragma unroll
              for (int k = 0; k < 16; ++k) qts = (s == k) ? QT4[k] : qts;
#pragma unroll 1
              for (int i = 0; i < 4; ++i) { const int qt = (int)((qts >> (24 - 8 * i)) & 0xffu);
                  idx_unit(lds, b, qt, IQ, IK, IWS, SEL, tid, wave, lane);
                  if (sref) dsa_unit<true>(lds, b, qt, DQ, DK, DV, DQ, SEL, tid, wave, lane); else dsa_unit<false>(lds, b, qt, DQ, DK, DV, DQ, SEL, tid, wave, lane); } }
        }
        SEAM(4);
    }
    if (IN(6)) { TID_LANE;
        pg8::Gemm g{FQ, Wa, TOK, DM, HW, DQ, Wb}; pg8::PairOrder S; S.so.init(TOK, DM, G, bx);
        pg8::EpiBranch E{GA, GB, MG};
        REP(6) pg8::gemm_phase<pg8::EpiBranch, pg8::PairOrder, true, true>(lds, g, S, E, wave, lane);
        SEAM(6);
    }
    if (IN(7)) { TID_LANE;
        pg8::Gemm g{MG, Wout, TOK, DM, DM, MG, Wout}; pg8::StaticOrder S; S.init(TOK, DM, G, bx);
        pg8::EpiRes<true, true, false, 2> E{nullptr, nullptr, XB, SS + (size_t)2 * TOK * 16};
        pg8::gemm_phase<pg8::EpiRes<true, true, false, 2>, pg8::StaticOrder, true, true>(lds, g, S, E, wave, lane);
        SEAM(7);
    }
    if (IN(8)) { TID_LANE;
        pg8::Gemm g{XB, Wgu2, TOK, NGU, DM, XB, Wgu2}; pg8::StaticOrder S; S.init(TOK, NGU, G, bx);
        pg8::EpiGateUp<false> E{HB, SS + (size_t)2 * TOK * 16, lds};
        REP(8) pg8::gemm_phase<pg8::EpiGateUp<false>, pg8::StaticOrder, true, true>(lds, g, S, E, wave, lane);
        SEAM(8);
    }
    if (IN(9)) { TID_LANE;
        pg8::Gemm g{HB, Wd2, TOK, DM, DFF, HB, Wd2}; pg8::StaticOrder S; S.init(TOK, DM, G, bx);
        pg8::EpiRes<true, false, true, 1> E{nullptr, out, XB, nullptr};
        pg8::gemm_phase<pg8::EpiRes<true, false, true, 1>, pg8::StaticOrder, true, true>(lds, g, S, E, wave, lane);
    }
#undef IN
#undef REP
#undef SEAM
}

extern "C" void kernel_launch(void* const* d_in, const int* in_sizes, int n_in, void* d_out, int out_size, void* d_ws, size_t ws_size, hipStream_t stream) {
    static int grid = 0;
    if (grid == 0) {
        if (n_in != 20 || in_sizes[0] != TOK * DM || out_size != TOK * DM || ws_size < WS_END) { fprintf(stderr, "kernel_launch: unexpected shapes (n_in %d, in0 %d, out %d, ws %zu); nothing launched\n", n_in, n_in > 0 ? in_sizes[0] : -1, out_size, ws_size); grid = -1; return; }
        int dev = 0, cus = 0, per_cu = 0;
        if (hipGetDevice(&dev) != hipSuccess || hipDeviceGetAttribute(&cus, hipDeviceAttributeMultiprocessorCount, dev) != hipSuccess) { grid = -1; return; }
        if (hipFuncSetAttribute((const void*)hyb_fwd, hipFuncAttributeMaxDynamicSharedMemorySize, LDS_BYTES) != hipSuccess) { fprintf(stderr, "kernel_launch: hipFuncSetAttribute failed\n"); grid = -1; return; }
        if (hipOccupancyMaxActiveBlocksPerMultiprocessor(&per_cu, (const void*)hyb_fwd, NTHREADS, LDS_BYTES) != hipSuccess || per_cu < 1) { fprintf(stderr, "kernel_launch: occupancy query says %d blocks per CU\n", per_cu); per_cu = 1; }
        (void)hipGetLastError();
        grid = cus;
    }
    if (grid < 0) return;
    if (hipMemsetAsync((char*)d_ws + WS_CTL, 0, CTL_ZERO_BYTES, stream) != hipSuccess) return;
    Args a{};
    for (int i = 0; i < 20; ++i) a.in[i] = (const float*)d_in[i];
    a.out = (float*)d_out; a.ws = (unsigned char*)d_ws;
    if (N_LAUNCHES == 1) {
        a.ph_lo = 0; a.ph_hi = NPHASE; a.li = 0;
        hipLaunchKernelGGL(hyb_fwd, dim3(grid), dim3(NTHREADS), LDS_BYTES, stream, a);
    } else {
        for (int li = 0; li < NPHASE; ++li) { a.ph_lo = li; a.ph_hi = li + 1; a.li = li; hipLaunchKernelGGL(hyb_fwd, dim3(grid), dim3(NTHREADS), LDS_BYTES, stream, a); }
    }
    const hipError_t le = hipPeekAtLastError();
    if (le != hipSuccess) fprintf(stderr, "kernel_launch: launch failed: %s\n", hipGetErrorName(le));
}
```

Before: 1.717 ms.

## Use XCD-local barriers with XCD-aligned work remap and panelized hidden buffers

Work units are renumbered by the XCD each workgroup runs on, so every row panel a phase produces is consumed on the same XCD. This allows phase seams to use a cheaper XCD-local barrier instead of a grid-wide one when the launch is uniform across 8 XCDs. The SwiGLU hidden tensor is also scattered into per-XCD panels that reuse the GA/GB/MG/FQ buffers, so it stays local. Separately, the indexer MFMA/VALU work is software-pipelined across heads and the GEMM priority boosting now wraps the waits. The risk is correctness: the local barrier depends on every cross-phase dependency staying within one XCD, and the panels alias buffers that later phases still need.

```diff
diff --git a/kernel.hip b/kernel.hip
--- a/kernel.hip
+++ b/kernel.hip
@@ -34,7 +34,12 @@
 __host__ __device__ __forceinline__ int perm32(int rho) { const int n = rho >> 4, i = rho & 15; return 8 * (i >> 2) + 4 * n + (i & 3); }
 
 struct Unit { int pm, pn, sel, par; };
-struct Gemm { const bf16_t* A; const bf16_t* Bt; int M, N, K; const bf16_t* A2; const bf16_t* Bt2; };
+struct HMap { const char* ga; const char* gb; const char* mg; const char* fq; };
+constexpr size_t H_PANEL_BYTES = (size_t)256 * 2816 * 2, XSLICE8 = (size_t)8 << 20, XSLICE4 = (size_t)4 << 20;
+static_assert(5 * H_PANEL_BYTES <= XSLICE8 && H_PANEL_BYTES <= XSLICE4, "hidden-tensor panels fit their slices");
+__host__ __device__ __forceinline__ const char* hpanel(const HMap& h, int pm) { const int x = pm >> 4, p = pm & 15;
+    return p < 5 ? h.ga + x * XSLICE8 + p * H_PANEL_BYTES : p < 10 ? h.gb + x * XSLICE8 + (p - 5) * H_PANEL_BYTES : p < 15 ? h.mg + x * XSLICE8 + (p - 10) * H_PANEL_BYTES : h.fq + x * XSLICE4; }
+struct Gemm { const bf16_t* A; const bf16_t* Bt; int M, N, K; const bf16_t* A2; const bf16_t* Bt2; HMap hm = {nullptr, nullptr, nullptr, nullptr}; };
 
 struct StaticOrder {
     int nM, nN, nwg, G, c;
@@ -80,7 +85,7 @@
 
 template <bool NORMED> struct EpiGateUp {
     static constexpr bool PERM = true, AFTER_DRAIN = false, CHAIN = false, ROWSTAT = !NORMED;
-    bf16_t* H; const float* ss; PG8_LAS unsigned char* lds;
+    HMap hm; const float* ss; PG8_LAS unsigned char* lds;
     __device__ __forceinline__ void operator()(const f32x4 (&acc)[2][2][4][2], const Unit& u, int wr, int wc, int fr, int fq) const {
         const int row0 = u.pm * BM + wr * 64 + fr, col0 = u.pn * HALF + wc * 32 + 8 * fq;
 #pragma unroll
@@ -97,7 +102,7 @@
 #pragma unroll
                     for (int e = 0; e < 4; ++e) rc[e] = __builtin_amdgcn_rcpf(dn[e]);
                     hv[n] = (g * up) * rc; }
-                __builtin_nontemporal_store(pack8(hv[0], hv[1]), (u32x4*)(H + (size_t)row * 2816 + col0)); }
+                __builtin_nontemporal_store(pack8(hv[0], hv[1]), (u32x4*)((bf16_t*)hpanel(hm, u.pm) + (size_t)(row - u.pm * BM) * 2816 + col0)); }
     }
 };
 template <bool BASE_B, bool WRITE_B, bool WRITE_F, int SCALE2> struct EpiRes {
@@ -251,6 +256,8 @@
 #define PG8_LDB(dst, b, h) do { _Pragma("unroll") for (int n = 0; n < 2; ++n) _Pragma("unroll") for (int k = 0; k < 2; ++k) dst[n][k] = *(const PG8_LAS bf16x8*)(lds + PG8_SB(b, h) + boff + n * 2048 + k * 1024); } while (0)
 #define PG8_MMA(ai, bj, At, Bt) do { __builtin_amdgcn_s_setprio(1); _Pragma("unroll") for (int m = 0; m < 4; ++m) _Pragma("unroll") for (int n = 0; n < 2; ++n) _Pragma("unroll") for (int k = 0; k < 2; ++k) \
         acc[ai][bj][m][n] = __builtin_amdgcn_mfma_f32_16x16x32_bf16(Bt[n][k], At[m][k], acc[ai][bj][m][n], 0, 0, 0); __builtin_amdgcn_s_setprio(0); } while (0)
+#define PG8_MMAR(ai, bj, At, Bt) do { _Pragma("unroll") for (int m = 0; m < 4; ++m) _Pragma("unroll") for (int n = 0; n < 2; ++n) _Pragma("unroll") for (int k = 0; k < 2; ++k) \
+        acc[ai][bj][m][n] = __builtin_amdgcn_mfma_f32_16x16x32_bf16(Bt[n][k], At[m][k], acc[ai][bj][m][n], 0, 0, 0); } while (0)
 #define PG8_WAIT_V(n) asm volatile("s_waitcnt vmcnt(" #n ")" ::: "memory")
 #define PG8_WAIT_L(n) asm volatile("s_waitcnt lgkmcnt(" #n ")" ::: "memory")
 #define PG8_BAR __builtin_amdgcn_s_barrier()
@@ -267,7 +274,7 @@
 #pragma unroll
                 for (int n = 0; n < 2; ++n) acc[a][b][m][n] = (f32x4){0.f, 0.f, 0.f, 0.f};
     bf16x8 At[4][2], B0[2][2], B1[2][2];
-    const char* cA = (const char*)(cur.sel ? g.A2 : g.A) + (size_t)cur.pm * tstep; const char* cB = (const char*)(cur.sel ? g.Bt2 : g.Bt) + (size_t)cur.pn * tstep;
+    const char* cA = g.hm.ga ? hpanel(g.hm, cur.pm) : (const char*)(cur.sel ? g.A2 : g.A) + (size_t)cur.pm * tstep; const char* cB = (const char*)(cur.sel ? g.Bt2 : g.Bt) + (size_t)cur.pn * tstep;
     S.a_ready(cur);
     if constexpr (Epi::ROWSTAT) rowstat_dma(E.ss, cur.pm, lds, wid, lane);
     if constexpr (SP2) {
@@ -286,7 +293,7 @@
     if constexpr (Epi::ROWSTAT) rowstat_fold(lds, 0, tid);
     for (;;) {
         const bool has_next = S.next(ui + 1, nxt);
-        const char* nA = has_next ? (const char*)(nxt.sel ? g.A2 : g.A) + (size_t)nxt.pm * tstep : cA; const char* nB = has_next ? (const char*)(nxt.sel ? g.Bt2 : g.Bt) + (size_t)nxt.pn * tstep : cB;
+        const char* nA = has_next ? (g.hm.ga ? hpanel(g.hm, nxt.pm) : (const char*)(nxt.sel ? g.A2 : g.A) + (size_t)nxt.pm * tstep) : cA; const char* nB = has_next ? (const char*)(nxt.sel ? g.Bt2 : g.Bt) + (size_t)nxt.pn * tstep : cB;
         for (int t = 0; t < nt; t += 2) {
             const bool last = (t == nt - 2);
             const char* a1 = cA + (size_t)(t + 1) * kstep;
@@ -295,13 +302,13 @@
             if (last && has_next) { S.a_ready(nxt); if constexpr (Epi::ROWSTAT) rowstat_dma(E.ss, nxt.pm, lds, wid, lane); }
             if constexpr (SP2) {
             PG8_LDB(B0, 0, 0); PG8_LDB(B1, 0, 1); PG8_SCHED; PG8_LDA(At, 0, 0); PG8_STAGE(PG8_SA(1, 1), a1 + hstep, voffA);
-            PG8_WAIT_V(8); PG8_WAIT_L(0); PG8_BAR; PG8_MMA(0, 0, At, B0); PG8_MMA(0, 1, At, B1); PG8_BAR; PG8_SCHED;
+            __builtin_amdgcn_s_setprio(1); PG8_WAIT_V(8); PG8_WAIT_L(0); PG8_BAR; PG8_MMAR(0, 0, At, B0); PG8_MMAR(0, 1, At, B1); __builtin_amdgcn_s_setprio(0); PG8_BAR; PG8_SCHED;
             PG8_LDA(At, 0, 1); PG8_STAGE(PG8_SB(0, 0), b2, voffB); PG8_STAGE(PG8_SB(0, 1), b2 + hstep, voffB); PG8_STAGE(PG8_SA(0, 0), a2, voffA);
-            PG8_WAIT_V(8); PG8_WAIT_L(0); PG8_BAR; PG8_MMA(1, 0, At, B0); PG8_MMA(1, 1, At, B1); PG8_BAR; PG8_SCHED;
+            __builtin_amdgcn_s_setprio(1); PG8_WAIT_V(8); PG8_WAIT_L(0); PG8_BAR; PG8_MMAR(1, 0, At, B0); PG8_MMAR(1, 1, At, B1); __builtin_amdgcn_s_setprio(0); PG8_BAR; PG8_SCHED;
             PG8_LDB(B0, 1, 0); PG8_LDB(B1, 1, 1); PG8_SCHED; PG8_LDA(At, 1, 0); PG8_STAGE(PG8_SA(0, 1), a2 + hstep, voffA);
-            PG8_WAIT_V(8); PG8_WAIT_L(0); PG8_BAR; PG8_MMA(0, 0, At, B0); PG8_MMA(0, 1, At, B1); PG8_BAR; PG8_SCHED;
+            __builtin_amdgcn_s_setprio(1); PG8_WAIT_V(8); PG8_WAIT_L(0); PG8_BAR; PG8_MMAR(0, 0, At, B0); PG8_MMAR(0, 1, At, B1); __builtin_amdgcn_s_setprio(0); PG8_BAR; PG8_SCHED;
             PG8_LDA(At, 1, 1); PG8_STAGE(PG8_SB(1, 0), b3, voffB); PG8_STAGE(PG8_SB(1, 1), b3 + hstep, voffB); PG8_STAGE(PG8_SA(1, 0), a3, voffA);
-            PG8_WAIT_V(8); PG8_WAIT_L(0); PG8_BAR; PG8_MMA(1, 0, At, B0); PG8_MMA(1, 1, At, B1); PG8_BAR; PG8_SCHED;
+            __builtin_amdgcn_s_setprio(1); PG8_WAIT_V(8); PG8_WAIT_L(0); PG8_BAR; PG8_MMAR(1, 0, At, B0); PG8_MMAR(1, 1, At, B1); __builtin_amdgcn_s_setprio(0); PG8_BAR; PG8_SCHED;
             } else {
             PG8_LDB(B0, 0, 0); PG8_SCHED; PG8_LDA(At, 0, 0); PG8_STAGE(PG8_SA(1, 1), a1 + hstep, voffA);
             PG8_WAIT_L(8); PG8_BAR; PG8_WAIT_L(0); PG8_MMA(0, 0, At, B0); PG8_BAR; PG8_SCHED;
@@ -349,6 +356,7 @@
 #undef PG8_LDA
 #undef PG8_LDB
 #undef PG8_MMA
+#undef PG8_MMAR
 #undef PG8_WAIT_V
 #undef PG8_WAIT_L
 #undef PG8_BAR
@@ -403,23 +411,26 @@
     if ((++_sp & 255u) == 0u) { if (xb_ld(&(bar)[XB_TMO])) break; if (_sp > XB_SPIN_CAP) { atomicAdd(&(bar)[XB_TMO], 1u); break; } } } } while (0)
 __device__ __forceinline__ int fresh_lane() { int l; asm volatile("v_mbcnt_lo_u32_b32 %0, -1, 0\n\tv_mbcnt_hi_u32_b32 %0, -1, %0" : "=v"(l)); return l; }
 struct XcdBarrier { unsigned* bar; unsigned x; volatile LAS unsigned* st; };
+#define XL_SUB(j)  (4096 + 64 * (j))
+#define XL_GEN(j)  (5120 + 64 * (j))
 __device__ __forceinline__ XcdBarrier xcd_barrier_post(unsigned* bar, volatile LAS unsigned* st, bool t0) {
     XcdBarrier b; b.bar = bar; b.x = xb_xcc_id(); b.st = st;
-    if (t0) (void)xb_add(&bar[XB_XCNT(b.x)], 1u);
+    if (t0) { st[4] = xb_add(&bar[XB_XCNT(b.x)], 1u); st[5] = b.x; }
     return b;
 }
-__device__ __forceinline__ void xcd_barrier_complete(unsigned* bar, unsigned x, unsigned& nloc, unsigned& nx) {
+__device__ __forceinline__ void xcd_barrier_complete(unsigned* bar, unsigned x, unsigned& nloc, unsigned& nx, unsigned& uni) {
     const unsigned G = gridDim.x * gridDim.y * gridDim.z;
-    unsigned sum, cnt, mine, sp = 0u;
+    unsigned sum, cnt, mine, sp = 0u, low8;
     for (;;) {
-        sum = 0u; cnt = 0u; mine = 0u;
-#pragma unroll
-        for (unsigned j = 0; j < 16; ++j) { const unsigned c = xb_ld(&bar[XB_XCNT(j)]); sum += c; cnt += (c > 0u) ? 1u : 0u; mine = (j == x) ? c : mine; }
+        sum = 0u; cnt = 0u; mine = 0u; low8 = 0u;
+#pragma unroll
+        for (unsigned j = 0; j < 16; ++j) { const unsigned c = xb_ld(&bar[XB_XCNT(j)]); sum += c; cnt += (c > 0u) ? 1u : 0u; mine = (j == x) ? c : mine; low8 += (j < 8u && c * 8u == G) ? 1u : 0u; }
         if (sum == G) break;
         __builtin_amdgcn_s_sleep(1);
         if ((++sp & 255u) == 0u) { if (xb_ld(&bar[XB_TMO])) break; if (sp > XB_SPIN_CAP) { atomicAdd(&bar[XB_TMO], 1u); break; } }
     }
     nloc = mine > 0u ? mine : 1u; nx = cnt > 0u ? cnt : 1u;
+    uni = (sum == G && cnt == 8u && low8 == 8u) ? 1u : 0u;
 }
 __device__ __forceinline__ void xcd_barrier(const XcdBarrier& b, bool t0) {
     asm volatile("s_waitcnt vmcnt(0)" ::: "memory");
@@ -428,7 +439,7 @@
         unsigned* bar = b.bar;
         __builtin_amdgcn_s_waitcnt(0);
         unsigned nloc = b.st[0], nx = b.st[1];
-        if (nloc == 0u) { xcd_barrier_complete(bar, b.x, nloc, nx); b.st[0] = nloc; b.st[1] = nx; }
+        if (nloc == 0u) { unsigned uni; xcd_barrier_complete(bar, b.x, nloc, nx, uni); b.st[0] = nloc; b.st[1] = nx; b.st[6] = uni; }
         const unsigned old = xb_add(&bar[XB_XSUB(b.x)], 1u);
         const unsigned gen = old / nloc;
         if (old + 1u == (gen + 1u) * nloc) {
@@ -446,6 +457,22 @@
             __builtin_amdgcn_fence(__ATOMIC_ACQUIRE, "agent");
             asm volatile("s_waitcnt vmcnt(0)" ::: "memory");
         }
+    }
+    __syncthreads();
+}
+
+__device__ __forceinline__ void xcd_local_barrier(const XcdBarrier& b, bool t0) {
+    asm volatile("s_waitcnt vmcnt(0)" ::: "memory");
+    __syncthreads();
+    if (t0) {
+        unsigned* bar = b.bar; const unsigned nloc = b.st[0];
+        const unsigned old = xb_add(&bar[XL_SUB(b.x)], 1u);
+        const unsigned gen = old / nloc;
+        const bool lastone = (old + 1u == (gen + 1u) * nloc);
+        if (lastone) (void)xb_add(&bar[XL_GEN(b.x)], 1u);
+        asm volatile("buffer_inv sc1" ::: "memory");
+        if (!lastone) XB_SPIN(xb_ld(&bar[XL_GEN(b.x)]) == gen, bar);
+        asm volatile("s_waitcnt vmcnt(0)" ::: "memory");
     }
     __syncthreads();
 }
@@ -579,27 +606,37 @@
     bf16x8 kf[2][4];
 #pragma unroll
     for (int ks = 0; ks < 4; ++ks) kf[0][ks] = kf0[ks];
-    bf16x8 qa[4], qc[4]; float wa, wc;
-#define IDX_QREAD(dst, wdst, h_) do { _Pragma("unroll") for (int ks = 0; ks < 4; ++ks) dst[ks] = *(const LAS bf16x8*)(qb + ((h_) * 4 + ks) * 1024); wdst = wql[(h_) * 32 + r32]; } while (0)
-#define IDX_HEAD(src, wsrc) do { f32x16 acc = f32x16{}; _Pragma("unroll") for (int ks = 0; ks < 4; ++ks) acc = MFMA32(kf[j & 1][ks], src[ks], acc); \
-        _Pragma("unroll") for (int r = 0; r < 16; ++r) { int xi = __float_as_int(acc[r]); xi = xi > 0 ? xi : 0; sc[r] = __builtin_fmaf(wsrc, __int_as_float(xi), sc[r]); } } while (0)
-    IDX_QREAD(qa, wa, 0);
+    bf16x8 qa[4], qc[4];
+#define IDX_SB __builtin_amdgcn_sched_barrier(0)
+#define IDX_QREAD(dst, h_) do { _Pragma("unroll") for (int ks = 0; ks < 4; ++ks) dst[ks] = *(const LAS bf16x8*)(qb + ((h_) * 4 + ks) * 1024); } while (0)
+#define IDX_VALU4(accP, wP, g_) do { _Pragma("unroll") for (int e = 0; e < 4; ++e) { int xi = __float_as_int(accP[4 * (g_) + e]); xi = xi > 0 ? xi : 0; float o_; \
+        asm("v_fma_f32 %0, %1, %2, %3" : "=v"(o_) : "v"(wP), "v"(xi), "v"(sc[4 * (g_) + e])); sc[4 * (g_) + e] = o_; } } while (0)
+#define IDX_STAGE(accN, qN, accP, hP) do { const float wP_ = wql[(hP) * 32 + r32]; IDX_SB; \
+        accN = MFMA32(kf[j & 1][0], qN[0], f32x16{}); IDX_SB; IDX_VALU4(accP, wP_, 0); IDX_SB; \
+        accN = MFMA32(kf[j & 1][1], qN[1], accN); IDX_SB; IDX_VALU4(accP, wP_, 1); IDX_SB; \
+        accN = MFMA32(kf[j & 1][2], qN[2], accN); IDX_SB; IDX_VALU4(accP, wP_, 2); IDX_SB; \
+        accN = MFMA32(kf[j & 1][3], qN[3], accN); IDX_SB; IDX_VALU4(accP, wP_, 3); IDX_SB; } while (0)
+    IDX_QREAD(qa, 0); IDX_QREAD(qc, 1);
 #pragma unroll
     for (int j = 0; j < 8; ++j) {
         const int kt = w + 8 * j;
         if (kt < nkt) {
-            f32x16 sc = f32x16{};
-#pragma unroll 1
-            for (int h = 0; h < 8; h += 2) {
-                IDX_QREAD(qc, wc, h + 1); __builtin_amdgcn_sched_barrier(0);
-                IDX_HEAD(qa, wa); __builtin_amdgcn_sched_barrier(0);
-                if (h == 0 && j < 7 && kt + 8 < nkt) { asm volatile("" : "+v"(koff)); const char* kp = kbase + koff + (j + 1) * 32768;
-#pragma unroll
-                    for (int ks = 0; ks < 4; ++ks) kf[(j + 1) & 1][ks] = *(const bf16x8*)(kp + ks * 32); }
-                __builtin_amdgcn_sched_barrier(0);
-                IDX_QREAD(qa, wa, (h + 2) & 7); __builtin_amdgcn_sched_barrier(0);
-                IDX_HEAD(qc, wc); __builtin_amdgcn_sched_barrier(0);
-            }
+            f32x16 sc = f32x16{}, accA = f32x16{}, accB;
+#pragma unroll
+            for (int ks = 0; ks < 4; ++ks) accA = MFMA32(kf[j & 1][ks], qa[ks], accA);
+            IDX_SB;
+            if (j < 7 && kt + 8 < nkt) { asm volatile("" : "+v"(koff)); const char* kp = kbase + koff + (j + 1) * 32768;
+#pragma unroll
+                for (int ks = 0; ks < 4; ++ks) kf[(j + 1) & 1][ks] = *(const bf16x8*)(kp + ks * 32); }
+            IDX_SB; IDX_QREAD(qa, 2); IDX_SB; IDX_STAGE(accB, qc, accA, 0);
+            IDX_QREAD(qc, 3); IDX_SB; IDX_STAGE(accA, qa, accB, 1);
+            IDX_QREAD(qa, 4); IDX_SB; IDX_STAGE(accB, qc, accA, 2);
+            IDX_QREAD(qc, 5); IDX_SB; IDX_STAGE(accA, qa, accB, 3);
+            IDX_QREAD(qa, 6); IDX_SB; IDX_STAGE(accB, qc, accA, 4);
+            IDX_QREAD(qc, 7); IDX_SB; IDX_STAGE(accA, qa, accB, 5);
+            IDX_QREAD(qa, 0); IDX_SB; IDX_STAGE(accB, qc, accA, 6);
+            IDX_QREAD(qc, 1); IDX_SB;
+            { const float wL_ = wql[7 * 32 + r32]; IDX_VALU4(accB, wL_, 0); IDX_VALU4(accB, wL_, 1); IDX_VALU4(accB, wL_, 2); IDX_VALU4(accB, wL_, 3); }
             const bool diag = (kt == qt);
             unsigned o[16];
 #pragma unroll
@@ -617,7 +654,9 @@
         }
     }
 #undef IDX_QREAD
-#undef IDX_HEAD
+#undef IDX_STAGE
+#undef IDX_VALU4
+#undef IDX_SB
     }
 #define IDX_UKEYS(j_, uk) unsigned uk[16]; if ((j_) < 6) { _Pragma("unroll") for (int r = 0; r < 16; ++r) uk[r] = u[(j_) < 6 ? (j_) : 0][r]; } else { _Pragma("unroll") for (int r4 = 0; r4 < 4; ++r4) { const v4u t_ = *(const LAS v4u*)(uw + ((j_) - 6) * 4096 + r4 * 1024); uk[4 * r4] = t_.x; uk[4 * r4 + 1] = t_.y; uk[4 * r4 + 2] = t_.z; uk[4 * r4 + 3] = t_.w; } }
     const unsigned nvalid = (unsigned)(q0 + r32 + 1);
@@ -926,6 +965,7 @@
     bf16* FQ = (bf16*)(ws + WS_FQ); bf16* DQ = (bf16*)(ws + WS_DQ); bf16* FK = (bf16*)(ws + WS_FK); bf16* FV = (bf16*)(ws + WS_FV); bf16* IQ = (bf16*)(ws + WS_IQ);
     bf16* DK = (bf16*)(ws + WS_DK); bf16* DV = (bf16*)(ws + WS_DV); bf16* IK = (bf16*)(ws + WS_IK); bf16* GA = (bf16*)(ws + WS_GA); bf16* GB = (bf16*)(ws + WS_GB);
     bf16* HB = (bf16*)(ws + WS_H); bf16* MG = (bf16*)(ws + WS_MG);
+    const pg8::HMap hmap{(const char*)GA, (const char*)GB, (const char*)MG, (const char*)FQ};
 
     { TID_LANE; for (int u = tid; u < (LDS_BYTES - LDSCTL_OFF) / 4; u += NTHREADS) ((LAS unsigned*)(lds + LDSCTL_OFF))[u] = 0u; }
     __syncthreads();
@@ -938,31 +978,35 @@
 #define REP(k) for (int rep_ = 0; rep_ < (((PROBE_DUP >> (k)) & 1) ? 2 : 1); ++rep_)
 #define IN(k) (lo <= (k) && (k) < hi)
 #define SEAM(k) do { if (IN(k) && IN((k) + 1)) xcd_barrier(bar, wave == 0 && fresh_lane() == 0); } while (0)
+#define SEAML(k) do { if (IN(k) && IN((k) + 1)) { if (uni) xcd_local_barrier(bar, wave == 0 && fresh_lane() == 0); else xcd_barrier(bar, wave == 0 && fresh_lane() == 0); } } while (0)
 
     const P0Args p0a{x, n1, wg1, wu1, wd1, nm, win, wa, wb, wout, n2, wg2, wu2, wd2, Wgu1, Wd1, Win, Wa, Wb, Wout, Wgu2, Wd2, XB, SS};
     if (IN(0)) { TID_LANE;
         REP(0) p0_prologue(p0a, lds, vcu, G, wave, lane);
         SEAM(0);
     }
+    const bool uni = (N_LAUNCHES == 1) && (MISC[8 + 6] != 0u);
+    const int vb = uni ? (int)(MISC[8 + 4] * 8u + MISC[8 + 5]) : bx;
+    const int vcu2 = (G % 8 == 0) ? (vb % 8) * (G / 8) + vb / 8 : vb;
     if (IN(1)) { TID_LANE;
-        pg8::Gemm g{XB, Wgu1, TOK, NGU, DM, XB, Wgu1}; pg8::StaticOrder S; S.init(TOK, NGU, G, bx);
-        pg8::EpiGateUp<true> E{HB, SS, lds};
+        pg8::Gemm g{XB, Wgu1, TOK, NGU, DM, XB, Wgu1}; pg8::StaticOrder S; S.init(TOK, NGU, G, vb);
+        pg8::EpiGateUp<true> E{hmap, SS, lds};
         REP(1) pg8::gemm_phase<pg8::EpiGateUp<true>, pg8::StaticOrder, true, true>(lds, g, S, E, wave, lane);
-        SEAM(1);
+        SEAML(1);
     }
     if (IN(2)) { TID_LANE;
-        pg8::Gemm g{HB, Wd1, TOK, DM, DFF, HB, Wd1}; pg8::StaticOrder S; S.init(TOK, DM, G, bx);
+        pg8::Gemm g{HB, Wd1, TOK, DM, DFF, HB, Wd1, hmap}; pg8::StaticOrder S; S.init(TOK, DM, G, vb);
         pg8::EpiRes<false, true, false, 1> E{x, nullptr, XB, SS + (size_t)TOK * 16};
         pg8::gemm_phase<pg8::EpiRes<false, true, false, 1>, pg8::StaticOrder, true, true>(lds, g, S, E, wave, lane);
-        SEAM(2);
+        SEAML(2);
     }
     if (IN(3)) { TID_LANE;
-        pg8::Gemm g{XB, Win, TOK, NIN, DM, XB, Win}; pg8::StaticOrder S; S.init(TOK, NIN, G, bx);
+        pg8::Gemm g{XB, Win, TOK, NIN, DM, XB, Win}; pg8::StaticOrder S; S.init(TOK, NIN, G, vb);
         if (tid < 256) { const float* gsrc = (tid < 64) ? gfq : (tid < 128) ? gfk : (tid < 192) ? gdq : gdk; *(LAS float*)(lds + pg8::GAIN_LDS + 4 * tid) = gsrc[tid & 63]; }
         if (tid < 8) *(LAS float*)(lds + pg8::BF_LDS + 4 * tid) = bforget[tid];
         pg8::EpiWin E{SS + (size_t)TOK * 16, FQ, FK, FV, DQ, DK, DV, IQ, IK, GA, GB, LOGF2, IWS, bforget, lds};
         REP(3) pg8::gemm_phase<pg8::EpiWin, pg8::StaticOrder, true, true>(lds, g, S, E, wave, lane);
-        SEAM(3);
+        SEAML(3);
     }
     if (IN(4)) { TID_LANE;
         { LAS float* lut = (LAS float*)(lds + AT_LUT);
@@ -977,7 +1021,7 @@
                                *(LAS float*)(lds + AT_QKB + 4) = 64.0f * C2 * dq * dk * 1.02f + mb * LOG2E; } }
           LDS_WAIT(); __syncthreads(); }
         const bool sref = (2.0f * *(const LAS float*)(lds + AT_QKB) < 96.0f) && (2.0f * *(const LAS float*)(lds + AT_QKB + 4) < 96.0f);
-        for (int it = vcu; it < 256; it += G) {
+        for (int it = vcu2; it < 256; it += G) {
             { const int pr = it >> 1, b = pr >> 3, h = pr & 7, odd = it & 1;
               cumsum_unit(lds, LOGF2 + (size_t)pr * SEQ, (LAS float*)(lds + AT_CUM), tid, wave, lane);
 #pragma unroll 1
@@ -994,28 +1038,28 @@
                   idx_unit(lds, b, qt, IQ, IK, IWS, SEL, tid, wave, lane);
                   if (sref) dsa_unit<true>(lds, b, qt, DQ, DK, DV, DQ, SEL, tid, wave, lane); else dsa_unit<false>(lds, b, qt, DQ, DK, DV, DQ, SEL, tid, wave, lane); } }
         }
-        SEAM(4);
+        SEAML(4);
     }
     if (IN(6)) { TID_LANE;
-        pg8::Gemm g{FQ, Wa, TOK, DM, HW, DQ, Wb}; pg8::PairOrder S; S.so.init(TOK, DM, G, bx);
+        pg8::Gemm g{FQ, Wa, TOK, DM, HW, DQ, Wb}; pg8::PairOrder S; S.so.init(TOK, DM, G, vb);
         pg8::EpiBranch E{GA, GB, MG};
         REP(6) pg8::gemm_phase<pg8::EpiBranch, pg8::PairOrder, true, true>(lds, g, S, E, wave, lane);
-        SEAM(6);
+        SEAML(6);
     }
     if (IN(7)) { TID_LANE;
-        pg8::Gemm g{MG, Wout, TOK, DM, DM, MG, Wout}; pg8::StaticOrder S; S.init(TOK, DM, G, bx);
+        pg8::Gemm g{MG, Wout, TOK, DM, DM, MG, Wout}; pg8::StaticOrder S; S.init(TOK, DM, G, vb);
         pg8::EpiRes<true, true, false, 2> E{nullptr, nullptr, XB, SS + (size_t)2 * TOK * 16};
         pg8::gemm_phase<pg8::EpiRes<true, true, false, 2>, pg8::StaticOrder, true, true>(lds, g, S, E, wave, lane);
-        SEAM(7);
+        SEAML(7);
     }
     if (IN(8)) { TID_LANE;
-        pg8::Gemm g{XB, Wgu2, TOK, NGU, DM, XB, Wgu2}; pg8::StaticOrder S; S.init(TOK, NGU, G, bx);
-        pg8::EpiGateUp<false> E{HB, SS + (size_t)2 * TOK * 16, lds};
+        pg8::Gemm g{XB, Wgu2, TOK, NGU, DM, XB, Wgu2}; pg8::StaticOrder S; S.init(TOK, NGU, G, vb);
+        pg8::EpiGateUp<false> E{hmap, SS + (size_t)2 * TOK * 16, lds};
         REP(8) pg8::gemm_phase<pg8::EpiGateUp<false>, pg8::StaticOrder, true, true>(lds, g, S, E, wave, lane);
-        SEAM(8);
+        SEAML(8);
     }
     if (IN(9)) { TID_LANE;
-        pg8::Gemm g{HB, Wd2, TOK, DM, DFF, HB, Wd2}; pg8::StaticOrder S; S.init(TOK, DM, G, bx);
+        pg8::Gemm g{HB, Wd2, TOK, DM, DFF, HB, Wd2, hmap}; pg8::StaticOrder S; S.init(TOK, DM, G, vb);
         pg8::EpiRes<true, false, true, 1> E{nullptr, out, XB, nullptr};
         pg8::gemm_phase<pg8::EpiRes<true, false, true, 1>, pg8::StaticOrder, true, true>(lds, g, S, E, wave, lane);
     }
```

Result: faster. 1.660 ms (-3.3%).
